# Optimization experiments

Hardware: AMD Instinct MI355X
Metric: run time of the kernel (lower is better)

Reference implementation:

```python
"""Hybrid interleaved backbone block for a diffusion / flow-matching generator over latent tokens.

Inputs
  x      (BATCH, SEQ, D_MODEL)      noisy latent tokens on a grid GRID_W wide (row = t // GRID_W, col = t % GRID_W)
  c      (BATCH, D_MODEL)           per-sample conditioning (timestep embedding + pooled condition)
  ctx    (BATCH, CTX_LEN, D_MODEL)  context tokens (plain sequence, no grid, no position)
  c_ctx  (D_MODEL,)                 learned constant modulation vector for context tokens
  plus per-layer weights (leading axis = layer, or = use-count of a mixer type).
Output
  latent stream (BATCH, SEQ, D_MODEL) after DEPTH post-norm layers.

Layer i uses token mixer (i mod 4): 0 bidirectional RG-LRU recurrent block, 1 differential attention,
2 bidirectional chunkwise retention, 3 banded-window grouped-query attention with sink logits; every layer
is followed by a squared-ReLU MLP. Each sub-layer: x <- LayerNorm(alpha * x + gate * f(x * (1 + scale) + shift)).
Context tokens are an un-noised prefix sharing all weights, modulated by c_ctx, reading only context tokens;
latent tokens read all latent and all context tokens.
"""
import math
import jax, jax.numpy as jnp
from jax import lax

D_MODEL = 2048
BATCH = 4
SEQ = 2048
DEPTH = 4

GRID_W = 64
CTX_LEN = 256
N_MIXERS = 4
DEEPNORM_ALPHA = (2 * DEPTH) ** 0.25
DEEPNORM_BETA = (8 * DEPTH) ** -0.25
LN_EPS = 1e-5
ADA_CHUNKS = 6
D_FF = 4 * D_MODEL
BLOCK = 128
ROPE_BASE = 10000.0
NEG_INF = -1e30

LRU_WIDTH = D_MODEL
LRU_BLOCK_W = 256
LRU_BLOCKS = LRU_WIDTH // LRU_BLOCK_W
LRU_CONV_W = 4
LRU_C = 8.0

DIF_HEADS = 16
DIF_DH = 64
DIF_DV = 2 * DIF_DH

RET_HEADS = 8
RET_DK = D_MODEL // RET_HEADS
RET_DV = 2 * RET_DK
RET_CHUNK = 128

SWA_HEADS = 32
SWA_KV_HEADS = 8
SWA_GROUP = SWA_HEADS // SWA_KV_HEADS
SWA_DH = 64
WINDOW = 128

F32 = jnp.float32


def layer_norm(x, g, b):
    xf = x.astype(F32)
    mu = jnp.mean(xf, -1, keepdims=True)
    var = jnp.mean(jnp.square(xf - mu), -1, keepdims=True)
    y = (xf - mu) * lax.rsqrt(var + LN_EPS)
    return (y * g.astype(F32) + b.astype(F32)).astype(x.dtype)


def rms_norm(x, g=None):
    xf = x.astype(F32)
    y = xf * lax.rsqrt(jnp.mean(jnp.square(xf), -1, keepdims=True) + LN_EPS)
    if g is not None:
        y = y * g.astype(F32)
    return y.astype(x.dtype)


def axial_rope_tables(rows, head_dim):
    row = jnp.repeat(jnp.arange(rows, dtype=F32), GRID_W)
    col = jnp.tile(jnp.arange(GRID_W, dtype=F32), rows)
    half = head_dim // 2
    inv_freq = ROPE_BASE ** (-jnp.arange(0, half, 2, dtype=F32) / half)
    ang_r = row[:, None] * inv_freq[None, :]
    ang_c = col[:, None] * inv_freq[None, :]
    ang = jnp.concatenate([ang_r, ang_r, ang_c, ang_c], -1)
    return jnp.cos(ang), jnp.sin(ang)


def apply_rope(x, cos, sin):
    shape = (1, cos.shape[0]) + (1,) * (x.ndim - 3) + (cos.shape[1],)
    x1, x2, x3, x4 = jnp.split(x, 4, axis=-1)
    rot = jnp.concatenate([-x2, x1, -x4, x3], -1)
    return (x * cos.reshape(shape) + rot * sin.reshape(shape)).astype(x.dtype)


def squared_relu_mlp(u, w1, w2):
    return jnp.square(jax.nn.relu(u @ w1)) @ w2


def depthwise_conv_centred(x, w, b):
    k = w.shape[0]
    left = k // 2
    right = k - 1 - left
    y = lax.conv_general_dilated(x, w[:, None, :], (1,), [(left, right)],
                                 dimension_numbers=('NWC', 'WIO', 'NWC'),
                                 feature_group_count=x.shape[-1])
    return y + b


def block_diag(x, w):
    nb, bw, _ = w.shape
    xb = x.reshape(x.shape[:-1] + (nb, bw))
    return jnp.einsum('bsnc,ncd->bsnd', xb, w).reshape(x.shape)


def rglru_coeffs(xc, w_gate, b_gate, lam):
    r = jax.nn.sigmoid((block_diag(xc, w_gate[0]) + b_gate[0]).astype(F32))
    i = jax.nn.sigmoid((block_diag(xc, w_gate[1]) + b_gate[1]).astype(F32))
    log_a = -LRU_C * r * jax.nn.softplus(-lam.astype(F32))
    a = jnp.exp(log_a)
    b = jnp.sqrt(-jnp.expm1(2.0 * log_a)) * (i * xc.astype(F32))
    return a, b


def linear_scan(a, b, h0=None):
    def combine(left, right):
        return left[0] * right[0], right[0] * left[1] + right[1]
    a_cum, h = lax.associative_scan(combine, (a, b), axis=1)
    if h0 is not None:
        h = h + a_cum * h0[:, None, :]
    return h


def rglru_direction(x_c, x_l, w_gate, b_gate, lam, reverse):
    fl = (lambda t: jnp.flip(t, 1)) if reverse else (lambda t: t)
    a_c, b_c = rglru_coeffs(fl(x_c), w_gate, b_gate, lam)
    h_c = linear_scan(a_c, b_c)
    a_l, b_l = rglru_coeffs(fl(x_l), w_gate, b_gate, lam)
    h_l = linear_scan(a_l, b_l, h_c[:, -1])
    return fl(h_c), fl(h_l)


def rglru_mixer(u_lat, u_ctx, w_in, conv_w, conv_b, gate_w, gate_b, lam, w_out, ctx_out):
    def branches(u):
        gate_br, rec_br = jnp.split(u @ w_in, 2, -1)
        return jax.nn.gelu(gate_br), depthwise_conv_centred(rec_br, conv_w, conv_b)
    gate_c, x_c = branches(u_ctx)
    gate_l, x_l = branches(u_lat)
    hc_f, hl_f = rglru_direction(x_c, x_l, gate_w[0], gate_b[0], lam[0], False)
    hc_b, hl_b = rglru_direction(x_c, x_l, gate_w[1], gate_b[1], lam[1], True)
    y_lat = (gate_l * (hl_f + hl_b).astype(gate_l.dtype)) @ w_out
    if not ctx_out:
        return y_lat, None
    y_ctx = (gate_c * (hc_f + hc_b).astype(gate_c.dtype)) @ w_out
    return y_lat, y_ctx


def diff_attention_mixer(u_lat, u_ctx, w_qkv, lam, subln, w_out, cos, sin, layer_idx, ctx_out):
    B, S, _ = u_lat.shape
    scale = DIF_DH ** -0.5
    lam_init = 0.8 - 0.6 * math.exp(-0.3 * layer_idx)
    lam_full = (jnp.exp(jnp.sum(lam[0] * lam[1]).astype(F32))
                - jnp.exp(jnp.sum(lam[2] * lam[3]).astype(F32)) + lam_init)

    def proj(u):
        q, k, v = jnp.split(u @ w_qkv, 3, -1)
        n = u.shape[:2]
        return (q.reshape(n + (DIF_HEADS, 2, DIF_DH)), k.reshape(n + (DIF_HEADS, 2, DIF_DH)),
                v.reshape(n + (DIF_HEADS, DIF_DV)))

    q_l, k_l, v_l = proj(u_lat)
    q_c, k_c, v_c = proj(u_ctx)
    q_l = apply_rope(q_l, cos, sin)
    k_l = apply_rope(k_l, cos, sin)
    k_all = jnp.concatenate([k_l, k_c], 1)
    v_all = jnp.concatenate([v_l, v_c], 1)

    def attend(q, k, v):
        s = jnp.einsum('bqhmd,bkhmd->bhmqk', q, k).astype(F32) * scale
        p = jax.nn.softmax(s, -1)
        attn = p[:, :, 0] - lam_full * p[:, :, 1]
        return jnp.einsum('bhqk,bkhe->bqhe', attn.astype(v.dtype), v)

    def finish(o):
        o = rms_norm(o, subln) * (1.0 - lam_init)
        return o.reshape(o.shape[:2] + (DIF_HEADS * DIF_DV,)) @ w_out

    nb = S // BLOCK
    q_blocks = jnp.moveaxis(q_l.reshape(B, nb, BLOCK, DIF_HEADS, 2, DIF_DH), 1, 0)
    o = lax.map(lambda qb: attend(qb, k_all, v_all), q_blocks)
    y_lat = finish(jnp.moveaxis(o, 0, 1).reshape(B, S, DIF_HEADS, DIF_DV))
    if not ctx_out:
        return y_lat, None
    y_ctx = finish(attend(q_c, k_c, v_c))
    return y_lat, y_ctx


def retention_log_decays():
    log_gf = jnp.log1p(-jnp.exp2(-5.0 - jnp.arange(RET_HEADS, dtype=F32)))
    return log_gf, log_gf[::-1]


def retention_intra(q, k, v, log_gf, log_gb):
    C = q.shape[2]
    idx = jnp.arange(C)
    rel = (idx[:, None] - idx[None, :]).astype(F32)
    lg = jnp.where(rel[None] >= 0, log_gf[:, None, None], log_gb[:, None, None])
    decay = jnp.exp(jnp.abs(rel)[None] * lg)
    s = jnp.einsum('bnihd,bnjhd->bnhij', q, k) * decay
    return jnp.einsum('bnhij,bnjhe->bnihe', s, v)


def retention_inter(q, k, v, log_g, state0=None):
    B, N, C, H, dk = q.shape
    dv = v.shape[-1]
    pos = jnp.arange(C, dtype=F32)[:, None]
    q_dec = jnp.exp((pos + 1.0) * log_g)
    k_dec = jnp.exp((C - 1.0 - pos) * log_g)
    c_dec = jnp.exp(C * log_g)[:, None, None]
    if state0 is None:
        state0 = jnp.zeros((B, H, dk, dv), F32)

    def step(R, xs):
        qc, kc, vc = xs
        out = jnp.einsum('bihd,bhde->bihe', qc * q_dec[:, :, None], R)
        R = c_dec * R + jnp.einsum('bjhd,bjhe->bhde', kc * k_dec[:, :, None], vc)
        return R, out

    R, out = lax.scan(step, state0, (jnp.moveaxis(q, 1, 0), jnp.moveaxis(k, 1, 0), jnp.moveaxis(v, 1, 0)))
    return jnp.moveaxis(out, 0, 1), R


def retention_mixer(u_lat, u_ctx, w_qkvg, w_out, ctx_out):
    log_gf, log_gb = retention_log_decays()

    def proj(u):
        q, k, v, g = jnp.split(u @ w_qkvg, [D_MODEL, 2 * D_MODEL, 2 * D_MODEL + RET_HEADS * RET_DV], -1)
        n = u.shape[:2]
        q = q.reshape(n + (RET_HEADS, RET_DK)).astype(F32) * (RET_DK ** -0.5)
        k = k.reshape(n + (RET_HEADS, RET_DK)).astype(F32)
        v = v.reshape(n + (RET_HEADS, RET_DV)).astype(F32)
        return q, k, v, g

    def chunks(t):
        return t.reshape((t.shape[0], t.shape[1] // RET_CHUNK, RET_CHUNK) + t.shape[2:])

    def unchunk(t):
        return t.reshape((t.shape[0], t.shape[1] * t.shape[2]) + t.shape[3:])

    def rev(t):
        return jnp.flip(t, 1)

    def finish(q, k, v, g, inter_f, inter_b):
        B, S = q.shape[:2]
        o = unchunk(retention_intra(chunks(q), chunks(k), chunks(v), log_gf, log_gb) + inter_f) + rev(unchunk(inter_b))
        o = rms_norm(o).reshape(B, S, RET_HEADS * RET_DV)
        return (jax.nn.silu(g) * o.astype(g.dtype)) @ w_out

    q_c, k_c, v_c, g_c = proj(u_ctx)
    q_l, k_l, v_l, g_l = proj(u_lat)
    inter_cf, s_f = retention_inter(chunks(q_c), chunks(k_c), chunks(v_c), log_gf)
    inter_cb, s_b = retention_inter(chunks(rev(q_c)), chunks(rev(k_c)), chunks(rev(v_c)), log_gb)
    inter_lf, _ = retention_inter(chunks(q_l), chunks(k_l), chunks(v_l), log_gf, s_f)
    inter_lb, _ = retention_inter(chunks(rev(q_l)), chunks(rev(k_l)), chunks(rev(v_l)), log_gb, s_b)
    y_lat = finish(q_l, k_l, v_l, g_l, inter_lf, inter_lb)
    if not ctx_out:
        return y_lat, None
    y_ctx = finish(q_c, k_c, v_c, g_c, inter_cf, inter_cb)
    return y_lat, y_ctx


def window_gqa_mixer(u_lat, u_ctx, w_qkv, sink, w_out, cos, sin, ctx_out):
    B, S, _ = u_lat.shape
    L = u_ctx.shape[1]
    scale = SWA_DH ** -0.5

    def proj(u):
        q, k, v = jnp.split(u @ w_qkv, [SWA_HEADS * SWA_DH, (SWA_HEADS + SWA_KV_HEADS) * SWA_DH], -1)
        n = u.shape[:2]
        return (q.reshape(n + (SWA_KV_HEADS, SWA_GROUP, SWA_DH)), k.reshape(n + (SWA_KV_HEADS, SWA_DH)),
                v.reshape(n + (SWA_KV_HEADS, SWA_DH)))

    q_l, k_l, v_l = proj(u_lat)
    q_c, k_c, v_c = proj(u_ctx)
    q_l = apply_rope(q_l, cos, sin)
    k_l = apply_rope(k_l, cos, sin)
    sink_hg = sink.astype(F32).reshape(SWA_KV_HEADS, SWA_GROUP)

    def softmax_with_sink(s):
        col = jnp.broadcast_to(sink_hg[None, :, :, None, None], s.shape[:-1] + (1,))
        return jax.nn.softmax(jnp.concatenate([s, col], -1), -1)[..., :-1]

    span = BLOCK + 2 * WINDOW
    k_pad = jnp.pad(k_l, ((0, 0), (WINDOW, WINDOW), (0, 0), (0, 0)))
    v_pad = jnp.pad(v_l, ((0, 0), (WINDOW, WINDOW), (0, 0), (0, 0)))
    rel = (jnp.arange(span)[None, :] - WINDOW) - jnp.arange(BLOCK)[:, None]
    band = jnp.abs(rel) <= WINDOW

    def block(n):
        start = n * BLOCK
        qb = lax.dynamic_slice_in_dim(q_l, start, BLOCK, 1)
        kb = lax.dynamic_slice_in_dim(k_pad, start, span, 1)
        vb = lax.dynamic_slice_in_dim(v_pad, start, span, 1)
        kpos = start - WINDOW + jnp.arange(span)
        valid = band & ((kpos >= 0) & (kpos < S))[None, :]
        s_win = jnp.where(valid, jnp.einsum('bqhgd,bshd->bhgqs', qb, kb).astype(F32) * scale, NEG_INF)
        s_ctx = jnp.einsum('bqhgd,bchd->bhgqc', qb, k_c).astype(F32) * scale
        p = softmax_with_sink(jnp.concatenate([s_win, s_ctx], -1)).astype(vb.dtype)
        return (jnp.einsum('bhgqs,bshd->bqhgd', p[..., :span], vb)
                + jnp.einsum('bhgqc,bchd->bqhgd', p[..., span:], v_c))

    o = lax.map(block, jnp.arange(S // BLOCK))
    y_lat = jnp.moveaxis(o, 0, 1).reshape(B, S, SWA_HEADS * SWA_DH) @ w_out
    if not ctx_out:
        return y_lat, None
    s_cc = jnp.einsum('bqhgd,bchd->bhgqc', q_c, k_c).astype(F32) * scale
    o_c = jnp.einsum('bhgqc,bchd->bqhgd', softmax_with_sink(s_cc).astype(v_c.dtype), v_c)
    y_ctx = o_c.reshape(B, L, SWA_HEADS * SWA_DH) @ w_out
    return y_lat, y_ctx


def setup_inputs(seed: int = 0) -> dict:
    key = jax.random.key(seed)
    ks = iter(jax.random.split(key, 32))
    D = D_MODEL

    def nrm(shape, scale):
        return jax.random.normal(next(ks), shape, F32) * scale

    def uses(kind):
        return len(range(kind, DEPTH, N_MIXERS))

    def lru_lambda_init(shape):
        a = jax.random.uniform(next(ks), shape, F32, 0.9, 0.999) ** (1.0 / LRU_C)
        return jnp.log(a) - jnp.log1p(-a)

    nA, nB, nC, nD = uses(0), uses(1), uses(2), uses(3)
    beta = DEEPNORM_BETA
    inputs = {}
    inputs['x'] = nrm((BATCH, SEQ, D), 1.0)
    inputs['c'] = nrm((BATCH, D), 1.0)
    inputs['ctx'] = nrm((BATCH, CTX_LEN, D), 1.0)
    inputs['c_ctx'] = nrm((D,), 1.0)
    inputs['ada_w'] = nrm((DEPTH, D, ADA_CHUNKS * D), 0.5 * D ** -0.5)
    inputs['ada_b'] = nrm((DEPTH, ADA_CHUNKS * D), 0.02)
    inputs['ln_g'] = 1.0 + nrm((DEPTH, 2, D), 0.02)
    inputs['ln_b'] = nrm((DEPTH, 2, D), 0.02)
    inputs['mlp_w1'] = nrm((DEPTH, D, D_FF), D ** -0.5)
    inputs['mlp_w2'] = nrm((DEPTH, D_FF, D), beta * D_FF ** -0.5)
    inputs['lru_w_in'] = nrm((nA, D, 2 * LRU_WIDTH), D ** -0.5)
    inputs['lru_conv_w'] = nrm((nA, LRU_CONV_W, LRU_WIDTH), LRU_CONV_W ** -0.5)
    inputs['lru_conv_b'] = nrm((nA, LRU_WIDTH), 0.02)
    inputs['lru_gate_w'] = nrm((nA, 2, 2, LRU_BLOCKS, LRU_BLOCK_W, LRU_BLOCK_W), LRU_BLOCK_W ** -0.5)
    inputs['lru_gate_b'] = nrm((nA, 2, 2, LRU_WIDTH), 0.02)
    inputs['lru_lambda'] = lru_lambda_init((nA, 2, LRU_WIDTH))
    inputs['lru_w_out'] = nrm((nA, LRU_WIDTH, D), beta * LRU_WIDTH ** -0.5)
    inputs['dif_w_qkv'] = nrm((nB, D, 3 * DIF_HEADS * DIF_DV), D ** -0.5)
    inputs['dif_lambda'] = nrm((nB, 4, DIF_DH), 0.1)
    inputs['dif_subln'] = 1.0 + nrm((nB, DIF_DV), 0.02)
    inputs['dif_w_out'] = nrm((nB, DIF_HEADS * DIF_DV, D), beta * (DIF_HEADS * DIF_DV) ** -0.5)
    inputs['ret_w_qkvg'] = nrm((nC, D, 2 * D + 2 * RET_HEADS * RET_DV), D ** -0.5)
    inputs['ret_w_out'] = nrm((nC, RET_HEADS * RET_DV, D), beta * (RET_HEADS * RET_DV) ** -0.5)
    inputs['swa_w_qkv'] = nrm((nD, D, (SWA_HEADS + 2 * SWA_KV_HEADS) * SWA_DH), D ** -0.5)
    inputs['swa_sink'] = nrm((nD, SWA_HEADS), 0.5)
    inputs['swa_w_out'] = nrm((nD, SWA_HEADS * SWA_DH, D), beta * (SWA_HEADS * SWA_DH) ** -0.5)
    return inputs


def reference(x, c, ctx, c_ctx, ada_w, ada_b, ln_g, ln_b, mlp_w1, mlp_w2,
              lru_w_in, lru_conv_w, lru_conv_b, lru_gate_w, lru_gate_b, lru_lambda, lru_w_out,
              dif_w_qkv, dif_lambda, dif_subln, dif_w_out,
              ret_w_qkvg, ret_w_out,
              swa_w_qkv, swa_sink, swa_w_out):
    ROWS = x.shape[1] // GRID_W
    cos_d, sin_d = axial_rope_tables(ROWS, DIF_DH)
    cos_w, sin_w = axial_rope_tables(ROWS, SWA_DH)
    h = x
    hc = ctx
    for i in range(DEPTH):
        kind, j = i % N_MIXERS, i // N_MIXERS
        ctx_out = i < DEPTH - 1
        m = jax.nn.silu(c) @ ada_w[i] + ada_b[i]
        mc = jax.nn.silu(c_ctx) @ ada_w[i] + ada_b[i]
        sh1, sc1, g1, sh2, sc2, g2 = jnp.split(m[:, None, :], ADA_CHUNKS, -1)
        csh1, csc1, cg1, csh2, csc2, cg2 = jnp.split(mc, ADA_CHUNKS, -1)
        u_l = h * (1 + sc1) + sh1
        u_c = hc * (1 + csc1) + csh1
        if kind == 0:
            y_l, y_c = rglru_mixer(u_l, u_c, lru_w_in[j], lru_conv_w[j], lru_conv_b[j], lru_gate_w[j],
                                   lru_gate_b[j], lru_lambda[j], lru_w_out[j], ctx_out)
        elif kind == 1:
            y_l, y_c = diff_attention_mixer(u_l, u_c, dif_w_qkv[j], dif_lambda[j], dif_subln[j], dif_w_out[j],
                                            cos_d, sin_d, i, ctx_out)
        elif kind == 2:
            y_l, y_c = retention_mixer(u_l, u_c, ret_w_qkvg[j], ret_w_out[j], ctx_out)
        else:
            y_l, y_c = window_gqa_mixer(u_l, u_c, swa_w_qkv[j], swa_sink[j], swa_w_out[j], cos_w, sin_w, ctx_out)
        h = layer_norm(DEEPNORM_ALPHA * h + g1 * y_l, ln_g[i, 0], ln_b[i, 0])
        f_l = squared_relu_mlp(h * (1 + sc2) + sh2, mlp_w1[i], mlp_w2[i])
        h = layer_norm(DEEPNORM_ALPHA * h + g2 * f_l, ln_g[i, 1], ln_b[i, 1])
        if ctx_out:
            hc = layer_norm(DEEPNORM_ALPHA * hc + cg1 * y_c, ln_g[i, 0], ln_b[i, 0])
            f_c = squared_relu_mlp(hc * (1 + csc2) + csh2, mlp_w1[i], mlp_w2[i])
            hc = layer_norm(DEEPNORM_ALPHA * hc + cg2 * f_c, ln_g[i, 1], ln_b[i, 1])
    return h
```

## Files before the change

### kernel.hip

```cpp
#include <hip/hip_runtime.h>
#include <cstdio>
#include <cstdint>

#ifndef MK_MULTI
#define MK_MULTI 0
#endif

#define LAS __attribute__((address_space(3)))
#define GAS __attribute__((address_space(1)))
typedef unsigned short bf16_t;
typedef short bf16x8 __attribute__((ext_vector_type(8)));
typedef float f32x4 __attribute__((ext_vector_type(4)));
typedef float f32x2 __attribute__((ext_vector_type(2)));
typedef float f32x16 __attribute__((ext_vector_type(16)));
typedef unsigned u32x4 __attribute__((ext_vector_type(4)));
typedef unsigned u32x2 __attribute__((ext_vector_type(2)));

constexpr int D = 2048, NB = 4, SEQ = 2048, CTX = 256, DEPTH = 4, FF = 8192;
constexpr int RL = NB * SEQ, RC = NB * CTX, R = RL + RC;
constexpr int NTOK = SEQ + CTX;
constexpr float LN_EPS = 1e-5f;
constexpr float ALPHA = 1.681792830507429f;
constexpr float LOG2E = 1.4426950408889634f;
constexpr int MODW = 6 * D;

constexpr size_t MiB = (size_t)1 << 20;
constexpr size_t WS_CTL = 0, CTL_BYTES = 1 * MiB;
constexpr size_t WS_MOD = 1 * MiB;
constexpr size_t WS_SP = 2 * MiB;
constexpr size_t WS_PART = 3 * MiB;
constexpr size_t WS_W = 11 * MiB;
constexpr size_t W_LRU_IN = WS_W, W_LRU_G = WS_W + 16 * MiB, W_LRU_OUT = WS_W + 20 * MiB, W_DIF_QKV = WS_W + 28 * MiB, W_DIF_OUT = WS_W + 52 * MiB,
                 W_RET_QKVG = WS_W + 60 * MiB, W_RET_OUT = WS_W + 108 * MiB, W_SWA_QKV = WS_W + 124 * MiB, W_SWA_OUT = WS_W + 136 * MiB,
                 W_MLP1 = WS_W + 144 * MiB, W_MLP2 = WS_W + 272 * MiB;
constexpr size_t WS_H = 411 * MiB, WS_T = 483 * MiB, WS_U = 555 * MiB, WS_X = 591 * MiB;
constexpr size_t X_ACT = WS_X;
constexpr size_t X_GG = WS_X, X_REC = WS_X + 36 * MiB, X_XCB = WS_X + 108 * MiB, X_XCF = WS_X + 144 * MiB, X_AB = WS_X + 216 * MiB, X_BB = WS_X + 360 * MiB,
                 X_CARRY = WS_X + 504 * MiB, X_YIN = WS_X + 512 * MiB;
constexpr size_t X_Q1 = WS_X, X_K1 = WS_X + 36 * MiB, X_VT1 = WS_X + 72 * MiB, X_OD = WS_X + 108 * MiB, X_DO = WS_X + 252 * MiB;
constexpr size_t X_Q2 = WS_X, X_K2 = WS_X + 36 * MiB, X_KTF = WS_X + 72 * MiB, X_KTB = WS_X + 108 * MiB, X_A3 = WS_X + 144 * MiB, X_B3 = WS_X + 252 * MiB,
                 X_KVT = WS_X + 468 * MiB, X_O2 = X_KVT, X_RO = WS_X, X_SG = WS_T;
constexpr size_t X_Q3 = WS_X, X_K3 = WS_X + 36 * MiB, X_VT3 = WS_X + 48 * MiB, X_AO = WS_X + 60 * MiB;
constexpr size_t WS_END = WS_X + 756 * MiB;

__device__ __forceinline__ unsigned cvt_pk_bf16(float lo, float hi) { unsigned r; asm volatile("v_cvt_pk_bf16_f32 %0, %1, %2" : "=v"(r) : "v"(lo), "v"(hi)); return r; }
__device__ __forceinline__ bf16_t f2bf(float x) { return (bf16_t)(cvt_pk_bf16(x, 0.f) & 0xffffu); }
__device__ __forceinline__ u32x2 pk4(f32x4 v) { u32x2 w; w.x = cvt_pk_bf16(v[0], v[1]); w.y = cvt_pk_bf16(v[2], v[3]); return w; }
__device__ __forceinline__ float bf2f(bf16_t u) { return __uint_as_float(((unsigned)u) << 16); }
__device__ __forceinline__ float ex2(float x) { return __builtin_amdgcn_exp2f(x); }
__device__ __forceinline__ float rcpf(float x) { return __builtin_amdgcn_rcpf(x); }
__device__ __forceinline__ float sigmoidf(float x) { return rcpf(1.f + ex2(-x * LOG2E)); }
__device__ __forceinline__ float siluf(float x) { return x * sigmoidf(x); }
__device__ __forceinline__ float gelu_tanh(float x) { const float z = 0.7978845608028654f * (x + 0.044715f * x * x * x); return x * rcpf(1.f + ex2(-2.f * LOG2E * z)); }
__device__ __forceinline__ int mod_row(int row) { return row < RL ? (row >> 11) : 4; }
__device__ __forceinline__ float wave_sum(float v) {
#pragma unroll
    for (int o = 1; o < 64; o <<= 1) v += __shfl_xor(v, o);
    return v;
}
__device__ __forceinline__ float ret_log2g(int h) {
    const float x = ex2(-5.f - (float)h);
    const float s = x * (1.f + x * (0.5f + x * (1.f / 3.f + x * (0.25f + x * (0.2f + x * (1.f / 6.f + x * (1.f / 7.f)))))));
    return -s * LOG2E;
}

namespace pg8 {
constexpr int BM = 256, BK = 64, HALF = 128, HTB = HALF * BK * 2, STAGE_BYTES = 8 * HTB, NXCD = 8, WGM = 8;
__host__ __device__ __forceinline__ int lds_byte(int r, int c) { const int st = (r >> 4) * 2 + (c >> 5), rr = r & 15, cc = c & 31, ob = rr * 64 + cc * 2; return st * 1024 + (ob ^ (((ob >> 9) & 1) << 5)); }
__host__ __device__ __forceinline__ void stage_rc(int b, int& Rr, int& C) { const int st = b / 1024, sb = b % 1024, swz = sb ^ (((sb >> 9) & 1) << 5); Rr = (st >> 1) * 16 + swz / 64; C = (st & 1) * 32 + (swz % 64) / 2; }

struct Unit { const char* a; const char* b; int pm, pn; };

template <class Map> struct Order {
    int nM, nN, nwg, G, c; Map map;
    __device__ __forceinline__ void init(int nM_, int nN_, int G_, int c_, const Map& m) { nM = nM_; nN = nN_; nwg = nM_ * nN_; G = G_; c = c_; map = m; }
    __device__ __forceinline__ bool next(int i, Unit& u) const {
        const long Lx = (long)i * G + c; if (Lx >= nwg) return false;
        int wgid = (int)Lx; { const int q = nwg / NXCD, r = nwg % NXCD, xcd = wgid % NXCD, off = wgid / NXCD; wgid = (xcd < r ? xcd * (q + 1) : r * (q + 1) + (xcd - r) * q) + off; }
        const int nig = WGM * nN, gid = wgid / nig, fm = gid * WGM, gsz = (nM - fm) < WGM ? (nM - fm) : WGM;
        u.pm = fm + ((wgid % nig) % gsz); u.pn = (wgid % nig) / gsz; map(u); return true;
    }
};

template <class Epi, class Sched, bool ALIGN_EPI>
__device__ __forceinline__ void gemm_phase(LAS unsigned char* lds, const int tid, const int K, const int lda, const int ldb, const Sched& S, const Epi& E) {
    const int wid = __builtin_amdgcn_readfirstlane(tid >> 6), lane = tid & 63, wr = wid >> 2, wc = wid & 3, fr = lane & 15, fq = lane >> 4;
    const int nt = K / BK;
    unsigned voffA[2], voffB[2];
#pragma unroll
    for (int i = 0; i < 2; ++i) { int Rr, C; stage_rc(tid * 16 + i * 8192, Rr, C); voffA[i] = (unsigned)(Rr * lda + C) * 2u; voffB[i] = (unsigned)(Rr * ldb + C) * 2u; }
    const size_t kstep = (size_t)(BK * 2);
    const size_t hstepA = (size_t)HALF * lda * 2, hstepB = (size_t)HALF * ldb * 2;
    const unsigned ldsw = (unsigned)wid * 1024u;
    const int aoff = lds_byte(wr * 64 + fr, fq * 8), boff = lds_byte(wc * 32 + fr, fq * 8);
#define PG8_SA(b, h) (((b) * 2 + (h)) * HTB)
#define PG8_SB(b, h) ((4 + (b) * 2 + (h)) * HTB)
#define PG8_STAGE(bufoff, gbase, voff) do { _Pragma("unroll") for (int _i = 0; _i < 2; ++_i) \
        __builtin_amdgcn_global_load_lds((const unsigned*)((const char*)(gbase) + (voff)[_i]), (LAS unsigned*)(lds + (bufoff) + ldsw + _i * 8192), 16, 0, 0); } while (0)
#define PG8_LDA(dst, b, h) do { _Pragma("unroll") for (int m = 0; m < 4; ++m) _Pragma("unroll") for (int k = 0; k < 2; ++k) dst[m][k] = *(const LAS bf16x8*)(lds + PG8_SA(b, h) + aoff + m * 2048 + k * 1024); } while (0)
#define PG8_LDB(dst, b, h) do { _Pragma("unroll") for (int n = 0; n < 2; ++n) _Pragma("unroll") for (int k = 0; k < 2; ++k) dst[n][k] = *(const LAS bf16x8*)(lds + PG8_SB(b, h) + boff + n * 2048 + k * 1024); } while (0)
#define PG8_MMA(ai, bj, At, Bt) do { __builtin_amdgcn_s_setprio(1); _Pragma("unroll") for (int m = 0; m < 4; ++m) _Pragma("unroll") for (int n = 0; n < 2; ++n) _Pragma("unroll") for (int k = 0; k < 2; ++k) \
        acc[ai][bj][m][n] = __builtin_amdgcn_mfma_f32_16x16x32_bf16(Bt[n][k], At[m][k], acc[ai][bj][m][n], 0, 0, 0); __builtin_amdgcn_s_setprio(0); } while (0)
#define PG8_WAIT_V(n) asm volatile("s_waitcnt vmcnt(" #n ")" ::: "memory")
#define PG8_WAIT_L(n) asm volatile("s_waitcnt lgkmcnt(" #n ")" ::: "memory")
#define PG8_BAR __builtin_amdgcn_s_barrier()
#define PG8_SCHED __builtin_amdgcn_sched_barrier(0)
    Unit cur, nxt; int ui = 0;
    if (!S.next(0, cur)) return;
    f32x4 acc[2][2][4][2];
#pragma unroll
    for (int a = 0; a < 2; ++a)
#pragma unroll
        for (int b = 0; b < 2; ++b)
#pragma unroll
            for (int m = 0; m < 4; ++m)
#pragma unroll
                for (int n = 0; n < 2; ++n) acc[a][b][m][n] = (f32x4){0.f, 0.f, 0.f, 0.f};
    bf16x8 At[4][2], B0[2][2], B1[2][2];
    const char* cA = cur.a; const char* cB = cur.b;
    PG8_STAGE(PG8_SB(0, 0), cB, voffB); PG8_STAGE(PG8_SB(0, 1), cB + hstepB, voffB); PG8_STAGE(PG8_SA(0, 0), cA, voffA); PG8_STAGE(PG8_SA(0, 1), cA + hstepA, voffA);
    if (wr == 1) PG8_BAR;
    PG8_WAIT_V(2); PG8_BAR;
    PG8_STAGE(PG8_SB(1, 0), cB + kstep, voffB); PG8_STAGE(PG8_SA(1, 0), cA + kstep, voffA); PG8_STAGE(PG8_SB(1, 1), cB + hstepB + kstep, voffB);
    PG8_WAIT_V(6); PG8_BAR;
#pragma unroll 1
    for (;;) {
        const bool has_next = S.next(ui + 1, nxt);
        const char* nA = has_next ? nxt.a : cA; const char* nB = has_next ? nxt.b : cB;
#pragma unroll 1
        for (int t = 0; t < nt; t += 2) {
            const bool last = (t == nt - 2);
            const char* a1 = cA + (size_t)(t + 1) * kstep;
            const char* a2 = last ? nA : cA + (size_t)(t + 2) * kstep; const char* b2 = last ? nB : cB + (size_t)(t + 2) * kstep;
            const char* a3 = a2 + kstep; const char* b3 = b2 + kstep;
            PG8_LDB(B0, 0, 0); PG8_LDB(B1, 0, 1); PG8_SCHED; PG8_LDA(At, 0, 0); PG8_STAGE(PG8_SA(1, 1), a1 + hstepA, voffA);
            PG8_WAIT_V(8); PG8_WAIT_L(0); PG8_BAR; PG8_MMA(0, 0, At, B0); PG8_MMA(0, 1, At, B1); PG8_BAR; PG8_SCHED;
            PG8_LDA(At, 0, 1); PG8_STAGE(PG8_SB(0, 0), b2, voffB); PG8_STAGE(PG8_SB(0, 1), b2 + hstepB, voffB); PG8_STAGE(PG8_SA(0, 0), a2, voffA);
            PG8_WAIT_V(8); PG8_WAIT_L(0); PG8_BAR; PG8_MMA(1, 0, At, B0); PG8_MMA(1, 1, At, B1); PG8_BAR; PG8_SCHED;
            PG8_LDB(B0, 1, 0); PG8_LDB(B1, 1, 1); PG8_SCHED; PG8_LDA(At, 1, 0); PG8_STAGE(PG8_SA(0, 1), a2 + hstepA, voffA);
            PG8_WAIT_V(8); PG8_WAIT_L(0); PG8_BAR; PG8_MMA(0, 0, At, B0); PG8_MMA(0, 1, At, B1); PG8_BAR; PG8_SCHED;
            PG8_LDA(At, 1, 1); PG8_STAGE(PG8_SB(1, 0), b3, voffB); PG8_STAGE(PG8_SB(1, 1), b3 + hstepB, voffB); PG8_STAGE(PG8_SA(1, 0), a3, voffA);
            PG8_WAIT_V(8); PG8_WAIT_L(0); PG8_BAR; PG8_MMA(1, 0, At, B0); PG8_MMA(1, 1, At, B1); PG8_BAR; PG8_SCHED;
        }
        if constexpr (ALIGN_EPI) { if (wr == 0) PG8_BAR; }
        { int efr = fr, efq = fq, ewr = wr, ewc = wc; asm volatile("" : "+v"(efr), "+v"(efq), "+s"(ewr), "+s"(ewc));
          E(acc, cur, ewr, ewc, efr, efq); }
        if (!has_next) break;
#pragma unroll
        for (int a = 0; a < 2; ++a)
#pragma unroll
            for (int b = 0; b < 2; ++b)
#pragma unroll
                for (int m = 0; m < 4; ++m)
#pragma unroll
                    for (int n = 0; n < 2; ++n) acc[a][b][m][n] = (f32x4){0.f, 0.f, 0.f, 0.f};
        cur = nxt; cA = nA; cB = nB; ++ui;
        if constexpr (ALIGN_EPI) { if (wr == 1) PG8_BAR; }
    }
    PG8_WAIT_V(0);
    if constexpr (!ALIGN_EPI) { if (wr == 0) PG8_BAR; }
    PG8_BAR;
#undef PG8_SA
#undef PG8_SB
#undef PG8_STAGE
#undef PG8_LDA
#undef PG8_LDB
#undef PG8_MMA
#undef PG8_WAIT_V
#undef PG8_WAIT_L
#undef PG8_BAR
#undef PG8_SCHED
}
}
using pg8::Unit;
typedef f32x4 Acc[2][2][4][2];
#define EPI_ROWS(ai, m) _Pragma("unroll") for (int ai = 0; ai < 2; ++ai) _Pragma("unroll") for (int m = 0; m < 4; ++m)
#define EPI_COLS(bj, n) _Pragma("unroll") for (int bj = 0; bj < 2; ++bj) _Pragma("unroll") for (int n = 0; n < 2; ++n)

struct MapPlain { const char* A; const char* B; size_t astep, bstep;
    __device__ __forceinline__ void operator()(Unit& u) const { u.a = A + (size_t)u.pm * astep; u.b = B + (size_t)u.pn * bstep; } };
struct MapLruGate { const char* XC; const char* WG;
    __device__ __forceinline__ void operator()(Unit& u) const { const int blk = (u.pn >> 1) & 7; u.a = XC + ((size_t)u.pm * 256 * D + blk * 256) * 2; u.b = WG + (size_t)u.pn * 256 * 256 * 2; } };
struct MapRetS { const char* Q; const char* Kk;
    __device__ __forceinline__ void operator()(Unit& u) const { const size_t o = ((size_t)u.pm * 256 * D + u.pn * 256) * 2; u.a = Q + o; u.b = Kk + o; } };
struct MapRetKV { const char* B3; const char* KTf; const char* KTb;
    __device__ __forceinline__ void operator()(Unit& u) const { const int half = u.pn & 1, dir = (u.pn >> 1) & 1, h = u.pn >> 2; const size_t ph = (size_t)u.pm * 8 + h;
        u.a = B3 + ((ph * 512 + half * 256) * 768 + 512) * 2; u.b = (dir ? KTb : KTf) + ph * 256 * 256 * 2; } };
struct MapRetOut { const char* A3; const char* B3;
    __device__ __forceinline__ void operator()(Unit& u) const { const int half = u.pn & 1, h = u.pn >> 1; const size_t ph = (size_t)u.pm * 8 + h;
        u.a = A3 + ((size_t)u.pm * 256 * 8 + h) * 768 * 2; u.b = B3 + (ph * 512 + half * 256) * 768 * 2; } };

struct EpiResid {
    const float* H; float* T; const float* gate;
    __device__ __forceinline__ void operator()(const Acc& acc, const Unit& u, int wr, int wc, int fr, int fq) const {
        EPI_ROWS(ai, m) { const int row = u.pm * 256 + ai * 128 + wr * 64 + m * 16 + fr; const float* gp = gate + (size_t)mod_row(row) * MODW;
            EPI_COLS(bj, n) { const int col = u.pn * 256 + bj * 128 + wc * 32 + n * 16 + fq * 4; const size_t o = (size_t)row * D + col;
                const f32x4 h = *(const f32x4*)(H + o), g = *(const f32x4*)(gp + col); *(f32x4*)(T + o) = h * ALPHA + g * acc[ai][bj][m][n]; }
            asm volatile("" ::: "memory"); }
    }
};
struct EpiMlpUp {
    bf16_t* O;
    __device__ __forceinline__ void operator()(const Acc& acc, const Unit& u, int wr, int wc, int fr, int fq) const {
        EPI_ROWS(ai, m) { const int row = u.pm * 256 + ai * 128 + wr * 64 + m * 16 + fr;
            EPI_COLS(bj, n) { const int col = u.pn * 256 + bj * 128 + wc * 32 + n * 16 + fq * 4; f32x4 v = acc[ai][bj][m][n];
#pragma unroll
                for (int j = 0; j < 4; ++j) { const float r = fmaxf(v[j], 0.f); v[j] = r * r; }
                *(u32x2*)(O + (size_t)row * FF + col) = pk4(v); } }
    }
};
struct EpiLruIn {
    bf16_t* GG; float* REC;
    __device__ __forceinline__ void operator()(const Acc& acc, const Unit& u, int wr, int wc, int fr, int fq) const {
        const bool isg = u.pn < 8;
        EPI_ROWS(ai, m) { const int row = u.pm * 256 + ai * 128 + wr * 64 + m * 16 + fr;
            EPI_COLS(bj, n) { const int col = (u.pn & 7) * 256 + bj * 128 + wc * 32 + n * 16 + fq * 4; f32x4 v = acc[ai][bj][m][n];
                if (isg) {
#pragma unroll
                    for (int j = 0; j < 4; ++j) v[j] = gelu_tanh(v[j]);
                    *(u32x2*)(GG + (size_t)row * D + col) = pk4(v);
                } else *(f32x4*)(REC + (size_t)row * D + col) = v; } }
    }
};
struct EpiLruGate {
    const float* XCF; const float* gb; const float* SP; float* AB; float* BB;
    __device__ __forceinline__ void operator()(const Acc& acc, const Unit& u, int wr, int wc, int fr, int fq) const {
        const int half = u.pn & 1, blk = (u.pn >> 1) & 7, dir = u.pn >> 4;
        EPI_ROWS(ai, m) { const int row = u.pm * 256 + ai * 128 + wr * 64 + m * 16 + fr;
#pragma unroll
            for (int n = 0; n < 2; ++n) { const int ch = blk * 256 + half * 128 + wc * 32 + n * 16 + fq * 4;
                const f32x4 br = *(const f32x4*)(gb + (dir * 2 + 0) * D + ch), bi = *(const f32x4*)(gb + (dir * 2 + 1) * D + ch), sp = *(const f32x4*)(SP + dir * D + ch);
                const f32x4 xc = *(const f32x4*)(XCF + (size_t)row * D + ch); const f32x4 rp = acc[ai][0][m][n] + br, ip = acc[ai][1][m][n] + bi; f32x4 av, bv;
#pragma unroll
                for (int j = 0; j < 4; ++j) { const float r = sigmoidf(rp[j]), ig = sigmoidf(ip[j]); const float la = sp[j] * r; const float a = ex2(la * LOG2E); const float y = 2.f * la;
                    const float om = (y > -0.1f) ? -(y * (1.f + y * (0.5f + y * (1.f / 6.f + y * (1.f / 24.f + y * (1.f / 120.f)))))) : (1.f - ex2(y * LOG2E));
                    av[j] = a; bv[j] = sqrtf(fmaxf(om, 0.f)) * ig * xc[j]; }
                const size_t o = ((size_t)dir * R + row) * D + ch; *(f32x4*)(AB + o) = av; *(f32x4*)(BB + o) = bv; }
            asm volatile("" ::: "memory"); }
    }
};
struct EpiQKV {
    bf16_t* Q; bf16_t* K; bf16_t* VT; int kcols, vshift, vheads;
    __device__ __forceinline__ void operator()(const Acc& acc, const Unit& u, int wr, int wc, int fr, int fq) const {
        const int col0 = u.pn * 256; const int type = col0 < D ? 0 : (col0 < D + kcols ? 1 : 2);
        if (type < 2) {
            float revf[4];
#pragma unroll
            for (int j = 0; j < 4; ++j) revf[j] = ex2(-(float)(fq * 4 + j) * (13.287712379549449f / 16.f)) * 0.15915494309189535f;
            const float qs = type == 0 ? 0.125f * LOG2E : 1.f;
            EPI_ROWS(ai, m) { const int row = u.pm * 256 + ai * 128 + wr * 64 + m * 16 + fr; const bool lat = row < RL; const int t = row & (SEQ - 1);
                const float pos = (wc & 1) ? (float)(t & 63) : (float)(t >> 6);
                float cs[4], sn[4];
#pragma unroll
                for (int j = 0; j < 4; ++j) { const float rv = pos * revf[j]; cs[j] = lat ? __builtin_amdgcn_cosf(rv) : 1.f; sn[j] = lat ? __builtin_amdgcn_sinf(rv) : 0.f; }
#pragma unroll
                for (int bj = 0; bj < 2; ++bj) { const f32x4 x0 = acc[ai][bj][m][0], x1 = acc[ai][bj][m][1]; f32x4 y0, y1;
#pragma unroll
                    for (int j = 0; j < 4; ++j) { y0[j] = (x0[j] * cs[j] - x1[j] * sn[j]) * qs; y1[j] = (x1[j] * cs[j] + x0[j] * sn[j]) * qs; }
                    const int col = col0 + bj * 128 + wc * 32 + fq * 4;
                    if (type == 0) { bf16_t* p = Q + (size_t)row * D + col; *(u32x2*)p = pk4(y0); *(u32x2*)(p + 16) = pk4(y1); }
                    else { bf16_t* p = K + (size_t)row * kcols + (col - D); *(u32x2*)p = pk4(y0); *(u32x2*)(p + 16) = pk4(y1); } } }
        } else {
            EPI_ROWS(ai, m) { const int row = u.pm * 256 + ai * 128 + wr * 64 + m * 16 + fr; const bool lat = row < RL;
                const int b = lat ? (row >> 11) : ((row - RL) >> 8), tk = lat ? (row & (SEQ - 1)) : (SEQ + ((row - RL) & (CTX - 1)));
                EPI_COLS(bj, n) { const int vc = col0 - D - kcols + bj * 128 + wc * 32 + n * 16 + fq * 4; const int hh = vc >> vshift, e = vc & ((1 << vshift) - 1);
                    bf16_t* p = VT + ((size_t)(b * vheads + hh) * (1 << vshift) + e) * NTOK + tk; const f32x4 v = acc[ai][bj][m][n];
#pragma unroll
                    for (int j = 0; j < 4; ++j) p[(size_t)j * NTOK] = f2bf(v[j]); } }
        }
    }
};
struct EpiRetQKVG {
    bf16_t* Q2; bf16_t* K2; bf16_t* KTf; bf16_t* KTb; bf16_t* A3; bf16_t* B3; bf16_t* SG;
    __device__ __forceinline__ void operator()(const Acc& acc, const Unit& u, int wr, int wc, int fr, int fq) const {
        const int pn = u.pn;
        if (pn < 8) { const int h = pn; const float lgf = ret_log2g(h), lgb = ret_log2g(7 - h);
            EPI_ROWS(ai, m) { const int pos = ai * 128 + wr * 64 + m * 16 + fr; const int row = u.pm * 256 + pos; const float df = ex2((float)(pos + 1) * lgf), db = ex2((float)(256 - pos) * lgb);
                EPI_COLS(bj, n) { const int d = bj * 128 + wc * 32 + n * 16 + fq * 4; const f32x4 q = acc[ai][bj][m][n] * 0.0625f;
                    *(u32x2*)(Q2 + (size_t)row * D + h * 256 + d) = pk4(q); bf16_t* ap = A3 + ((size_t)row * 8 + h) * 768 + d;
                    *(u32x2*)ap = pk4(q * df); *(u32x2*)(ap + 256) = pk4(q * db); } }
        } else if (pn < 16) { const int h = pn - 8; const float lgf = ret_log2g(h), lgb = ret_log2g(7 - h);
            EPI_ROWS(ai, m) { const int pos = ai * 128 + wr * 64 + m * 16 + fr; const int row = u.pm * 256 + pos; const float df = ex2((float)(255 - pos) * lgf), db = ex2((float)pos * lgb);
                EPI_COLS(bj, n) { const int d = bj * 128 + wc * 32 + n * 16 + fq * 4; const f32x4 k = acc[ai][bj][m][n];
                    *(u32x2*)(K2 + (size_t)row * D + h * 256 + d) = pk4(k); const size_t to = (((size_t)u.pm * 8 + h) * 256 + d) * 256 + pos;
#pragma unroll
                    for (int j = 0; j < 4; ++j) { KTf[to + j * 256] = f2bf(k[j] * df); KTb[to + j * 256] = f2bf(k[j] * db); } } }
        } else if (pn < 32) { const int h = (pn - 16) >> 1, half = (pn - 16) & 1;
            EPI_ROWS(ai, m) { const int pos = ai * 128 + wr * 64 + m * 16 + fr;
                EPI_COLS(bj, n) { const int e = half * 256 + bj * 128 + wc * 32 + n * 16 + fq * 4; const f32x4 v = acc[ai][bj][m][n];
                    bf16_t* p = B3 + (((size_t)u.pm * 8 + h) * 512 + e) * 768 + 512 + pos;
#pragma unroll
                    for (int j = 0; j < 4; ++j) p[j * 768] = f2bf(v[j]); } }
        } else {
            EPI_ROWS(ai, m) { const int row = u.pm * 256 + ai * 128 + wr * 64 + m * 16 + fr;
                EPI_COLS(bj, n) { const int col = (pn - 32) * 256 + bj * 128 + wc * 32 + n * 16 + fq * 4; f32x4 v = acc[ai][bj][m][n];
#pragma unroll
                    for (int j = 0; j < 4; ++j) v[j] = siluf(v[j]);
                    *(u32x2*)(SG + (size_t)row * 4096 + col) = pk4(v); } }
        }
    }
};
struct EpiRetS {
    bf16_t* A3;
    __device__ __forceinline__ void operator()(const Acc& acc, const Unit& u, int wr, int wc, int fr, int fq) const {
        const int h = u.pn; const float lgf = ret_log2g(h), lgb = ret_log2g(7 - h);
        EPI_ROWS(ai, m) { const int i = ai * 128 + wr * 64 + m * 16 + fr; const int row = u.pm * 256 + i;
            EPI_COLS(bj, n) { const int j0 = bj * 128 + wc * 32 + n * 16 + fq * 4; f32x4 v = acc[ai][bj][m][n];
#pragma unroll
                for (int j = 0; j < 4; ++j) { const int rel = i - (j0 + j); v[j] *= rel >= 0 ? ex2((float)rel * lgf) : ex2((float)(-rel) * lgb); }
                *(u32x2*)(A3 + ((size_t)row * 8 + h) * 768 + 512 + j0) = pk4(v); } }
    }
};
struct EpiRetKV {
    float* KVT;
    __device__ __forceinline__ void operator()(const Acc& acc, const Unit& u, int wr, int wc, int fr, int fq) const {
        const int half = u.pn & 1, hd = u.pn >> 1;
        float* base = KVT + (((size_t)u.pm * 16 + hd) * 512 + half * 256) * 256;
        EPI_ROWS(ai, m) { const int r = ai * 128 + wr * 64 + m * 16 + fr;
            EPI_COLS(bj, n) { const int c = bj * 128 + wc * 32 + n * 16 + fq * 4; *(f32x4*)(base + (size_t)r * 256 + c) = acc[ai][bj][m][n]; } }
    }
};
struct EpiRetOut {
    float* O2;
    __device__ __forceinline__ void operator()(const Acc& acc, const Unit& u, int wr, int wc, int fr, int fq) const {
        EPI_ROWS(ai, m) { const int row = u.pm * 256 + ai * 128 + wr * 64 + m * 16 + fr;
            EPI_COLS(bj, n) { const int c = u.pn * 256 + bj * 128 + wc * 32 + n * 16 + fq * 4; *(f32x4*)(O2 + (size_t)row * 4096 + c) = acc[ai][bj][m][n]; } }
    }
};

template <int DV, bool OUTBF>
__device__ __forceinline__ void attn_unit(LAS unsigned char* lds, const int tid, const bf16_t* q, int ldq, const bf16_t* k0, const bf16_t* k1, int ldk,
                                          const bf16_t* vt0, const bf16_t* vt1, int ldvt, int nt0, int nt1, bool band, int qpos0, int kpos0,
                                          bool has_sink, float sink_l2, void* o, int ldo) {
    constexpr int KT_BYTES = 64 * 144, VT_BYTES = DV * 136, BUF = KT_BYTES + VT_BYTES, NV = DV / 64, NDV = DV / 32;
    const int lane = tid & 63, w = tid >> 6, c32 = lane & 31, hi = lane >> 5, srow = tid >> 3, sch = tid & 7;
    bf16x8 qf[4];
#pragma unroll
    for (int ks = 0; ks < 4; ++ks) qf[ks] = *(const bf16x8*)(q + (size_t)(32 * w + c32) * ldq + ks * 16 + hi * 8);
    f32x16 oacc[NDV];
#pragma unroll
    for (int i = 0; i < NDV; ++i)
#pragma unroll
        for (int r = 0; r < 16; ++r) oacc[i][r] = 0.f;
    float m_run = -1e30f, l_run = 0.f;
    const int ntile = nt0 + nt1;
    u32x4 kreg, vreg[NV];
    { const bf16_t* kp = nt0 > 0 ? k0 : k1; const bf16_t* vp = nt0 > 0 ? vt0 : vt1;
      kreg = *(const u32x4*)(kp + (size_t)srow * ldk + sch * 8);
#pragma unroll
      for (int i = 0; i < NV; ++i) vreg[i] = *(const u32x4*)(vp + (size_t)(srow + 64 * i) * ldvt + sch * 8); }
#pragma unroll 1
    for (int t = 0; t < ntile; ++t) {
        LAS unsigned char* kb = lds + (t & 1) * BUF; LAS unsigned char* vb = kb + KT_BYTES;
        *(LAS u32x4*)(kb + srow * 144 + sch * 16) = kreg;
#pragma unroll
        for (int i = 0; i < NV; ++i) { LAS unsigned char* p = vb + (srow + 64 * i) * 136 + sch * 16; *(LAS u32x2*)p = (u32x2){vreg[i].x, vreg[i].y}; *(LAS u32x2*)(p + 8) = (u32x2){vreg[i].z, vreg[i].w}; }
        __syncthreads();
        if (t + 1 < ntile) { const int t1 = t + 1; const bf16_t* kp = t1 < nt0 ? k0 + (size_t)(t1 * 64) * ldk : k1 + (size_t)((t1 - nt0) * 64) * ldk;
            const bf16_t* vp = t1 < nt0 ? vt0 + t1 * 64 : vt1 + (t1 - nt0) * 64;
            kreg = *(const u32x4*)(kp + (size_t)srow * ldk + sch * 8);
#pragma unroll
            for (int i = 0; i < NV; ++i) vreg[i] = *(const u32x4*)(vp + (size_t)(srow + 64 * i) * ldvt + sch * 8); }
        f32x16 sacc[2];
#pragma unroll
        for (int a = 0; a < 2; ++a) {
#pragma unroll
            for (int r = 0; r < 16; ++r) sacc[a][r] = 0.f;
#pragma unroll
            for (int ks = 0; ks < 4; ++ks) { const bf16x8 kf = *(const LAS bf16x8*)(kb + (32 * a + c32) * 144 + ks * 32 + hi * 16); sacc[a] = __builtin_amdgcn_mfma_f32_32x32x16_bf16(kf, qf[ks], sacc[a], 0, 0, 0); }
        }
        if (band && t < nt0) { const int qp = qpos0 + 32 * w + c32;
#pragma unroll
            for (int a = 0; a < 2; ++a)
#pragma unroll
                for (int r = 0; r < 16; ++r) { const int kp = kpos0 + t * 64 + 32 * a + (r & 3) + 8 * (r >> 2) + 4 * hi; const int dlt = kp - qp; if (dlt > 128 || dlt < -128) sacc[a][r] = -INFINITY; } }
        float mx = -INFINITY;
#pragma unroll
        for (int a = 0; a < 2; ++a)
#pragma unroll
            for (int r = 0; r < 16; ++r) mx = fmaxf(mx, sacc[a][r]);
        mx = fmaxf(mx, __shfl_xor(mx, 32));
        const float mnew = fmaxf(m_run, mx), alpha = ex2(m_run - mnew); m_run = mnew;
        float ls = 0.f;
#pragma unroll
        for (int a = 0; a < 2; ++a)
#pragma unroll
            for (int r = 0; r < 16; ++r) { const float p = ex2(sacc[a][r] - mnew); sacc[a][r] = p; ls += p; }
        l_run = l_run * alpha + ls;
#pragma unroll
        for (int i = 0; i < NDV; ++i)
#pragma unroll
            for (int r = 0; r < 16; ++r) oacc[i][r] *= alpha;
        bf16x8 pf[4];
#pragma unroll
        for (int a = 0; a < 2; ++a)
#pragma unroll
            for (int jj = 0; jj < 2; ++jj) { u32x4 wv; wv.x = cvt_pk_bf16(sacc[a][8 * jj + 0], sacc[a][8 * jj + 1]); wv.y = cvt_pk_bf16(sacc[a][8 * jj + 2], sacc[a][8 * jj + 3]);
                wv.z = cvt_pk_bf16(sacc[a][8 * jj + 4], sacc[a][8 * jj + 5]); wv.w = cvt_pk_bf16(sacc[a][8 * jj + 6], sacc[a][8 * jj + 7]); pf[2 * a + jj] = __builtin_bit_cast(bf16x8, wv); }
#pragma unroll
        for (int i = 0; i < NDV; ++i)
#pragma unroll
            for (int j = 0; j < 4; ++j) { const LAS unsigned char* p = vb + (32 * i + c32) * 136 + (16 * j + 4 * hi) * 2; const u32x2 lo = *(const LAS u32x2*)p, hh = *(const LAS u32x2*)(p + 16);
                const u32x4 wv = (u32x4){lo.x, lo.y, hh.x, hh.y}; oacc[i] = __builtin_amdgcn_mfma_f32_32x32x16_bf16(__builtin_bit_cast(bf16x8, wv), pf[j], oacc[i], 0, 0, 0); }
    }
    float lt = l_run + __shfl_xor(l_run, 32);
    if (has_sink) lt += ex2(sink_l2 - m_run);
    const float inv = 1.f / lt;
    const int row = 32 * w + c32;
#pragma unroll
    for (int i = 0; i < NDV; ++i)
#pragma unroll
        for (int g = 0; g < 4; ++g) { const int col = 32 * i + 8 * g + 4 * hi; const f32x4 v = (f32x4){oacc[i][4 * g], oacc[i][4 * g + 1], oacc[i][4 * g + 2], oacc[i][4 * g + 3]} * inv;
            if (OUTBF) *(u32x2*)((bf16_t*)o + (size_t)row * ldo + col) = pk4(v); else *(f32x4*)((float*)o + (size_t)row * ldo + col) = v; }
    __syncthreads();
}

#define XB_TMO      128
#define XB_XCNT(j)  (256  + 64 * (j))
#define XB_XSUB(j)  (1280 + 64 * (j))
#define XB_XGEN(j)  (2304 + 64 * (j))
#define XB_TOP      3328
#define XB_TOPGEN   3392
#define XCD_BAR_WORDS 3456
#define XB_SPIN_CAP (1u << 18)
__device__ __forceinline__ unsigned xb_ld(unsigned* p)              { return __hip_atomic_load(p, __ATOMIC_RELAXED, __HIP_MEMORY_SCOPE_AGENT); }
__device__ __forceinline__ unsigned xb_add(unsigned* p, unsigned v) { return __hip_atomic_fetch_add(p, v, __ATOMIC_RELAXED, __HIP_MEMORY_SCOPE_AGENT); }
__device__ __forceinline__ unsigned xb_xcc_id() { return (unsigned)__builtin_amdgcn_s_getreg((3 << 11) | 20) & 0xFu; }
#define XB_SPIN(cond, bar) do { unsigned _sp = 0; while (cond) { __builtin_amdgcn_s_sleep(1); \
    if ((++_sp & 255u) == 0u) { if (xb_ld(&(bar)[XB_TMO])) break; if (_sp > XB_SPIN_CAP) { atomicAdd(&(bar)[XB_TMO], 1u); break; } } } } while (0)
struct XcdBarrier { unsigned* bar; unsigned x; volatile LAS unsigned* st; };
__device__ __forceinline__ XcdBarrier xcd_barrier_post(unsigned* bar, volatile LAS unsigned* st) {
    XcdBarrier b; b.bar = bar; b.x = xb_xcc_id(); b.st = st;
    if (threadIdx.x == 0) (void)xb_add(&bar[XB_XCNT(b.x)], 1u);
    return b;
}
__device__ __forceinline__ void xcd_barrier_complete(unsigned* bar, unsigned x, unsigned& nloc, unsigned& nx) {
    const unsigned G = gridDim.x * gridDim.y * gridDim.z;
    unsigned sum, cnt, mine, sp = 0u;
    for (;;) {
        sum = 0u; cnt = 0u; mine = 0u;
#pragma unroll
        for (unsigned j = 0; j < 16; ++j) { const unsigned c = xb_ld(&bar[XB_XCNT(j)]); sum += c; cnt += (c > 0u) ? 1u : 0u; mine = (j == x) ? c : mine; }
        if (sum == G) break;
        __builtin_amdgcn_s_sleep(1);
        if ((++sp & 255u) == 0u) { if (xb_ld(&bar[XB_TMO])) break; if (sp > XB_SPIN_CAP) { atomicAdd(&bar[XB_TMO], 1u); break; } }
    }
    nloc = mine > 0u ? mine : 1u; nx = cnt > 0u ? cnt : 1u;
}
__device__ __forceinline__ void xcd_barrier(const XcdBarrier& b) {
    asm volatile("s_waitcnt vmcnt(0)" ::: "memory");
    __syncthreads();
    if (threadIdx.x == 0) {
        unsigned* bar = b.bar;
        __builtin_amdgcn_s_waitcnt(0);
        unsigned nloc = b.st[0], nx = b.st[1];
        if (nloc == 0u) { xcd_barrier_complete(bar, b.x, nloc, nx); b.st[0] = nloc; b.st[1] = nx; }
        const unsigned old = xb_add(&bar[XB_XSUB(b.x)], 1u);
        const unsigned gen = old / nloc;
        if (old + 1u == (gen + 1u) * nloc) {
            __builtin_amdgcn_fence(__ATOMIC_RELEASE, "agent");
            asm volatile("s_waitcnt vmcnt(0)" ::: "memory");
            const unsigned og = xb_add(&bar[XB_TOP], 1u);
            const unsigned tg = og / nx;
            if (og + 1u == (tg + 1u) * nx) xb_add(&bar[XB_TOPGEN], 1u);
            else XB_SPIN(xb_ld(&bar[XB_TOPGEN]) == tg, bar);
            __builtin_amdgcn_fence(__ATOMIC_ACQUIRE, "agent");
            xb_add(&bar[XB_XGEN(b.x)], 1u);
            asm volatile("s_waitcnt vmcnt(0)" ::: "memory");
        } else {
            XB_SPIN(xb_ld(&bar[XB_XGEN(b.x)]) == gen, bar);
            __builtin_amdgcn_fence(__ATOMIC_ACQUIRE, "agent");
            asm volatile("s_waitcnt vmcnt(0)" ::: "memory");
        }
    }
    __syncthreads();
}

constexpr int NWAVES = 8, NTHR = 512;
constexpr int RING_BYTES = 131072, MISC_OFF = RING_BYTES + 320, LDS_BYTES = 147456;
constexpr int CW_BAR = 4096;
constexpr int NPHASE = 3 + 12 * DEPTH;

struct Args { const float* in[26]; float* out; unsigned char* ws; int ph_lo, ph_hi; };
enum { I_X = 0, I_C, I_CTX, I_CCTX, I_ADAW, I_ADAB, I_LNG, I_LNB, I_W1, I_W2, I_LIN, I_LCW, I_LCB, I_LGW, I_LGB, I_LLAM, I_LOUT, I_DQKV, I_DLAM, I_DSUB, I_DOUT, I_RQKVG, I_ROUT, I_SQKV, I_SSINK, I_SOUT };

__device__ __forceinline__ unsigned pk2(float lo, float hi) { return cvt_pk_bf16(lo, hi); }
__device__ __forceinline__ void tr_item(const float* W, int ldw, bf16_t* WT, int ldt, int k0, int n0, LAS float* scr, int lane) {
#pragma unroll 8
    for (int i = 0; i < 32; ++i) { const int kk = 2 * i + (lane >> 5); scr[kk * 33 + (lane & 31)] = W[(size_t)(k0 + kk) * ldw + n0 + (lane & 31)]; }
    asm volatile("s_waitcnt lgkmcnt(0)" ::: "memory");
    const int c = lane & 7;
#pragma unroll
    for (int j = 0; j < 4; ++j) { const int n = (lane >> 3) + 8 * j; const LAS float* s = scr + (8 * c) * 33 + n;
        u32x4 o; o.x = pk2(s[0 * 33], s[1 * 33]); o.y = pk2(s[2 * 33], s[3 * 33]); o.z = pk2(s[4 * 33], s[5 * 33]); o.w = pk2(s[6 * 33], s[7 * 33]);
        *(u32x4*)(WT + (size_t)(n0 + n) * ldt + k0 + 8 * c) = o; }
    asm volatile("s_waitcnt lgkmcnt(0)" ::: "memory");
}
__device__ __forceinline__ void tr_job(const float* W, int K, int N, bf16_t* WT, LAS float* scr, int lane, int gw, int NGW, int& base) {
    const int nblk = N / 32, nitems = (K / 64) * nblk;
    for (int it = ((gw - base) % NGW + NGW) % NGW; it < nitems; it += NGW) tr_item(W, N, WT, K, 64 * (it / nblk), 32 * (it % nblk), scr, lane);
    base += nitems;
}

__device__ __forceinline__ unsigned char* launder_ptr(unsigned char* p) { unsigned long long w = (unsigned long long)p; unsigned l = (unsigned)w, h = (unsigned)(w >> 32);
    asm volatile("" : "+v"(l), "+v"(h)); l = __builtin_amdgcn_readfirstlane(l); h = __builtin_amdgcn_readfirstlane(h); return (unsigned char*)(((unsigned long long)h << 32) | l); }
__device__ __forceinline__ const float* input_ptr(const Args& a, int k) { asm volatile("" : "+v"(k)); k = __builtin_amdgcn_readfirstlane(k); return a.in[k]; }
#define PHFN __device__ __forceinline__
PHFN void ph_lru_in(LAS unsigned char* lds, const int tid, unsigned char* ws, int G, int bid) {
    pg8::Order<MapPlain> S; S.init(R / 256, 16, G, bid, MapPlain{(const char*)(ws + WS_U), (const char*)(ws + W_LRU_IN), (size_t)256 * D * 2, (size_t)256 * D * 2});
    EpiLruIn E{(bf16_t*)(ws + X_GG), (float*)(ws + X_REC)};
    pg8::gemm_phase<EpiLruIn, pg8::Order<MapPlain>, true>(lds, tid, D, D, D, S, E);
}
PHFN void ph_lru_gate(LAS unsigned char* lds, const int tid, unsigned char* ws, const float* gb, int G, int bid) {
    pg8::Order<MapLruGate> S; S.init(R / 256, 32, G, bid, MapLruGate{(const char*)(ws + X_XCB), (const char*)(ws + W_LRU_G)});
    EpiLruGate E{(const float*)(ws + X_XCF), gb, (const float*)(ws + WS_SP), (float*)(ws + X_AB), (float*)(ws + X_BB)};
    pg8::gemm_phase<EpiLruGate, pg8::Order<MapLruGate>, true>(lds, tid, 256, D, 256, S, E);
}
PHFN void ph_qkv(LAS unsigned char* lds, const int tid, unsigned char* ws, int swa, int G, int bid) {
    pg8::Order<MapPlain> S; S.init(R / 256, swa ? 12 : 24, G, bid, MapPlain{(const char*)(ws + WS_U), (const char*)(ws + (swa ? W_SWA_QKV : W_DIF_QKV)), (size_t)256 * D * 2, (size_t)256 * D * 2});
    EpiQKV E{(bf16_t*)(ws + X_Q1), (bf16_t*)(ws + X_K1), (bf16_t*)(ws + (swa ? X_VT3 : X_VT1)), swa ? 512 : 2048, swa ? 6 : 7, swa ? 8 : 16};
    pg8::gemm_phase<EpiQKV, pg8::Order<MapPlain>, true>(lds, tid, D, D, D, S, E);
}
PHFN void ph_ret_qkvg(LAS unsigned char* lds, const int tid, unsigned char* ws, int G, int bid) {
    pg8::Order<MapPlain> S; S.init(R / 256, 48, G, bid, MapPlain{(const char*)(ws + WS_U), (const char*)(ws + W_RET_QKVG), (size_t)256 * D * 2, (size_t)256 * D * 2});
    EpiRetQKVG E{(bf16_t*)(ws + X_Q2), (bf16_t*)(ws + X_K2), (bf16_t*)(ws + X_KTF), (bf16_t*)(ws + X_KTB), (bf16_t*)(ws + X_A3), (bf16_t*)(ws + X_B3), (bf16_t*)(ws + X_SG)};
    pg8::gemm_phase<EpiRetQKVG, pg8::Order<MapPlain>, true>(lds, tid, D, D, D, S, E);
}
PHFN void ph_ret_s(LAS unsigned char* lds, const int tid, unsigned char* ws, int G, int bid) {
    pg8::Order<MapRetS> S; S.init(R / 256, 8, G, bid, MapRetS{(const char*)(ws + X_Q2), (const char*)(ws + X_K2)});
    EpiRetS E{(bf16_t*)(ws + X_A3)};
    pg8::gemm_phase<EpiRetS, pg8::Order<MapRetS>, true>(lds, tid, 256, D, D, S, E);
}
PHFN void ph_ret_kv(LAS unsigned char* lds, const int tid, unsigned char* ws, int G, int bid) {
    pg8::Order<MapRetKV> S; S.init(R / 256, 32, G, bid, MapRetKV{(const char*)(ws + X_B3), (const char*)(ws + X_KTF), (const char*)(ws + X_KTB)});
    EpiRetKV E{(float*)(ws + X_KVT)};
    pg8::gemm_phase<EpiRetKV, pg8::Order<MapRetKV>, true>(lds, tid, 256, 768, 256, S, E);
}
PHFN void ph_ret_out(LAS unsigned char* lds, const int tid, unsigned char* ws, int G, int bid) {
    pg8::Order<MapRetOut> S; S.init(R / 256, 16, G, bid, MapRetOut{(const char*)(ws + X_A3), (const char*)(ws + X_B3)});
    EpiRetOut E{(float*)(ws + X_O2)};
    pg8::gemm_phase<EpiRetOut, pg8::Order<MapRetOut>, true>(lds, tid, 768, 8 * 768, 768, S, E);
}
template <int K> PHFN void ph_resid(LAS unsigned char* lds, const int tid, unsigned char* ws, const bf16_t* A, const bf16_t* W, int nrows, const float* gate, int G, int bid) {
    pg8::Order<MapPlain> S; S.init(nrows / 256, 8, G, bid, MapPlain{(const char*)A, (const char*)W, (size_t)256 * K * 2, (size_t)256 * K * 2});
    EpiResid E{(const float*)(ws + WS_H), (float*)(ws + WS_T), gate};
    pg8::gemm_phase<EpiResid, pg8::Order<MapPlain>, true>(lds, tid, K, K, K, S, E);
}
PHFN void ph_up(LAS unsigned char* lds, const int tid, unsigned char* ws, int layer, int nrows, int G, int bid) {
    pg8::Order<MapPlain> S; S.init(nrows / 256, FF / 256, G, bid, MapPlain{(const char*)(ws + WS_U), (const char*)(ws + W_MLP1) + (size_t)layer * D * FF * 2, (size_t)256 * D * 2, (size_t)256 * D * 2});
    EpiMlpUp E{(bf16_t*)(ws + X_ACT)};
    pg8::gemm_phase<EpiMlpUp, pg8::Order<MapPlain>, true>(lds, tid, D, D, D, S, E);
}
PHFN void ph_attn_dif(LAS unsigned char* lds, const int tid, unsigned char* ws, int G, int bid) {
    const bf16_t* Q1 = (const bf16_t*)(ws + X_Q1); const bf16_t* K1 = (const bf16_t*)(ws + X_K1); const bf16_t* VT1 = (const bf16_t*)(ws + X_VT1); float* OD = (float*)(ws + X_OD);
#pragma unroll 1
    for (int u = bid; u < 1152; u += G) {
        int b, h, mm, qrow, nt0;
        if (u < 1024) { const int qb = u & 7; mm = (u >> 3) & 1; h = (u >> 4) & 15; b = u >> 8; qrow = b * SEQ + qb * 256; nt0 = 32; }
        else { const int v = u - 1024; mm = v & 1; h = (v >> 1) & 15; b = v >> 5; qrow = RL + b * CTX; nt0 = 0; }
        const int hc = h * 128 + mm * 64;
        const bf16_t* vt = VT1 + ((size_t)(b * 16 + h) * 128) * NTOK;
        attn_unit<128, false>(lds, tid, Q1 + (size_t)qrow * D + hc, D, K1 + (size_t)(b * SEQ) * D + hc, K1 + (size_t)(RL + b * CTX) * D + hc, D,
                              vt, vt + SEQ, NTOK, nt0, 4, false, 0, 0, false, 0.f, OD + (size_t)mm * R * D + (size_t)qrow * D + h * 128, D);
    }
}
PHFN void ph_attn_swa(LAS unsigned char* lds, const int tid, unsigned char* ws, const float* sink, int G, int bid) {
    const bf16_t* Q3 = (const bf16_t*)(ws + X_Q3); const bf16_t* K3 = (const bf16_t*)(ws + X_K3); const bf16_t* VT3 = (const bf16_t*)(ws + X_VT3); bf16_t* AO = (bf16_t*)(ws + X_AO);
#pragma unroll 1
    for (int u = bid; u < 1024; u += G) {
        const int qb = u & 7, hq = (u >> 3) & 31, b = u >> 8, kvh = hq >> 2; const int qrow = b * SEQ + qb * 256;
        const int klo = qb * 256 - 128 < 0 ? 0 : qb * 256 - 128, khi = qb * 256 + 384 > SEQ ? SEQ : qb * 256 + 384;
        const bf16_t* vt = VT3 + ((size_t)(b * 8 + kvh) * 64) * NTOK;
        attn_unit<64, true>(lds, tid, Q3 + (size_t)qrow * D + hq * 64, D, K3 + (size_t)(b * SEQ + klo) * 512 + kvh * 64, K3 + (size_t)(RL + b * CTX) * 512 + kvh * 64, 512,
                            vt + klo, vt + SEQ, NTOK, (khi - klo) / 64, 4, true, qb * 256, klo, true, sink[hq] * LOG2E, AO + (size_t)qrow * D + hq * 64, D);
    }
}

__global__ void __launch_bounds__(NTHR, 2) fwd(Args args) {
    extern __shared__ __attribute__((aligned(16))) unsigned char lds_raw[];
    LAS unsigned char* lds = (LAS unsigned char*)lds_raw;
    for (int u = threadIdx.x; u < (LDS_BYTES - RING_BYTES) / 4; u += NTHR) ((LAS unsigned*)(lds + RING_BYTES))[u] = 0u;
    __syncthreads();
    (void)xcd_barrier_post((unsigned*)(args.ws + WS_CTL) + CW_BAR, (volatile LAS unsigned*)(lds + MISC_OFF) + 8);
#ifdef PH_TEST
    const int lo = PH_TEST, hi = PH_TEST + 1;
#else
    const int lo = args.ph_lo, hi = args.ph_hi;
#endif
#define IN(k) (lo <= (k) && (k) < hi)
#define PH_BEGIN() int tid = threadIdx.x, bid = blockIdx.x, G = gridDim.x; unsigned char* ws = launder_ptr(args.ws); \
    asm volatile("" : "+v"(tid), "+v"(bid), "+v"(G)); bid = __builtin_amdgcn_readfirstlane(bid); G = __builtin_amdgcn_readfirstlane(G); \
    const int lane = tid & 63, wave = __builtin_amdgcn_readfirstlane(tid >> 6); \
    const int gw = bid * NWAVES + wave, NGW = G * NWAVES; const size_t gtid = (size_t)bid * NTHR + tid, NGT = (size_t)G * NTHR; \
    (void)lane; (void)wave; (void)gw; (void)NGW; (void)gtid; (void)NGT; \
    float* MOD = (float*)(ws + WS_MOD); float* SP = (float*)(ws + WS_SP); float* PART = (float*)(ws + WS_PART); \
    float* Hs = (float*)(ws + WS_H); float* Ts = (float*)(ws + WS_T); bf16_t* Us = (bf16_t*)(ws + WS_U); \
    (void)MOD; (void)SP; (void)PART; (void)Hs; (void)Ts; (void)Us;
#define INP(k) input_ptr(args, (k))
#define SEAM(k) do { if ((k) + 1 < hi) { unsigned char* wsb = launder_ptr(args.ws); XcdBarrier bar; bar.bar = (unsigned*)(wsb + WS_CTL) + CW_BAR; bar.x = xb_xcc_id(); \
    bar.st = (volatile LAS unsigned*)(lds + MISC_OFF) + 8; xcd_barrier(bar); } } while (0)

    if (IN(0)) { PH_BEGIN();
        LAS float* sl = (LAS float*)(lds + 81920);
        for (int i = tid; i < 5 * D; i += NTHR) { const int r = i >> 11, k = i & (D - 1); const float v = r < 4 ? INP(I_C)[r * D + k] : INP(I_CCTX)[k]; sl[i] = siluf(v); }
        __syncthreads();
        for (int task = gw; task < 4 * 8 * 48; task += NGW) {
            const int cc = task % 48, ks = (task / 48) & 7, l = task / 384; const int n0 = cc * 256 + lane * 4;
            const float* wp = INP(I_ADAW) + ((size_t)l * D + ks * 256) * MODW + n0;
            f32x4 a0 = {0, 0, 0, 0}, a1 = a0, a2 = a0, a3 = a0, a4 = a0;
#pragma unroll 8
            for (int k = 0; k < 256; ++k) { const f32x4 wv = *(const f32x4*)(wp + (size_t)k * MODW); const int kk = ks * 256 + k;
                a0 += wv * sl[kk]; a1 += wv * sl[D + kk]; a2 += wv * sl[2 * D + kk]; a3 += wv * sl[3 * D + kk]; a4 += wv * sl[4 * D + kk]; }
            float* pp = PART + ((size_t)(ks * 4 + l) * 5) * MODW + n0;
            *(f32x4*)(pp) = a0; *(f32x4*)(pp + MODW) = a1; *(f32x4*)(pp + 2 * MODW) = a2; *(f32x4*)(pp + 3 * MODW) = a3; *(f32x4*)(pp + 4 * MODW) = a4;
        }
        LAS float* scr = (LAS float*)(lds + wave * 8448);
        int base = 0;
        tr_job(INP(I_LIN), D, 4096, (bf16_t*)(ws + W_LRU_IN), scr, lane, gw, NGW, base);
        {
            const int nitems = 64 * 16;
            for (int it = ((gw - base) % NGW + NGW) % NGW; it < nitems; it += NGW) { const int sb = it >> 4, kb = (it >> 2) & 3, nb = it & 3;
                const int half = sb & 1, blk = (sb >> 1) & 7, g = (sb >> 4) & 1, dir = sb >> 5;
                const float* src = INP(I_LGW) + (size_t)(((dir * 2 + g) * 8 + blk)) * 65536 + half * 128;
                bf16_t* dst = (bf16_t*)(ws + W_LRU_G) + ((size_t)(((dir * 8 + blk) * 2 + half) * 256 + g * 128)) * 256;
                tr_item(src, 256, dst, 256, 64 * kb, 32 * nb, scr, lane); }
            base += nitems;
        }
        tr_job(INP(I_LOUT), D, D, (bf16_t*)(ws + W_LRU_OUT), scr, lane, gw, NGW, base);
        tr_job(INP(I_DQKV), D, 6144, (bf16_t*)(ws + W_DIF_QKV), scr, lane, gw, NGW, base);
        tr_job(INP(I_DOUT), D, D, (bf16_t*)(ws + W_DIF_OUT), scr, lane, gw, NGW, base);
        tr_job(INP(I_RQKVG), D, 12288, (bf16_t*)(ws + W_RET_QKVG), scr, lane, gw, NGW, base);
        tr_job(INP(I_ROUT), 4096, D, (bf16_t*)(ws + W_RET_OUT), scr, lane, gw, NGW, base);
        tr_job(INP(I_SQKV), D, 3072, (bf16_t*)(ws + W_SWA_QKV), scr, lane, gw, NGW, base);
        tr_job(INP(I_SOUT), D, D, (bf16_t*)(ws + W_SWA_OUT), scr, lane, gw, NGW, base);
#pragma unroll 1
        for (int l = 0; l < DEPTH; ++l) {
            tr_job(INP(I_W1) + (size_t)l * D * FF, D, FF, (bf16_t*)(ws + W_MLP1) + (size_t)l * D * FF, scr, lane, gw, NGW, base);
            tr_job(INP(I_W2) + (size_t)l * D * FF, FF, D, (bf16_t*)(ws + W_MLP2) + (size_t)l * D * FF, scr, lane, gw, NGW, base);
        }
        __syncthreads();
        SEAM(0);
    }
    if (IN(1)) { PH_BEGIN();
        for (size_t i = gtid; i < (size_t)4 * 5 * MODW; i += NGT) { const int n = (int)(i % MODW); const int l = (int)(i / (5 * MODW));
            float s = INP(I_ADAB)[l * MODW + n];
#pragma unroll
            for (int ks = 0; ks < 8; ++ks) s += PART[(size_t)ks * 4 * 5 * MODW + i];
            MOD[i] = s; }
        for (size_t i = gtid; i < 2 * D; i += NGT) { const float lam = INP(I_LLAM)[i]; const float x = ex2(-lam * LOG2E);
            const float sp = x < 0.05f ? x * (1.f + x * (-0.5f + x * (1.f / 3.f + x * (-0.25f + x * (0.2f - x * (1.f / 6.f)))))) : logf(1.f + x);
            SP[i] = -8.f * sp; }
        SEAM(1);
    }
    if (IN(2)) { PH_BEGIN();
        for (size_t i = gtid; i < (size_t)R * (D / 4); i += NGT) { const int row = (int)(i >> 9), c4 = (int)(i & 511) * 4;
            const f32x4 v = row < RL ? *(const f32x4*)(INP(I_X) + (size_t)row * D + c4) : *(const f32x4*)(INP(I_CTX) + (size_t)(row - RL) * D + c4);
            const float* mp = MOD + (size_t)mod_row(row) * MODW; const f32x4 sh = *(const f32x4*)(mp + c4), sc = *(const f32x4*)(mp + D + c4);
            *(f32x4*)(Hs + (size_t)row * D + c4) = v; *(u32x2*)(Us + (size_t)row * D + c4) = pk4(v * (sc + 1.f) + sh); }
        SEAM(2);
    }

#pragma unroll 1
    for (int layer = 0; layer < DEPTH; ++layer) {
        const int Lb = 3 + 12 * layer;
        const int nrows = layer == DEPTH - 1 ? RL : R;
#define LAYER_VARS() const float* modl = MOD + (size_t)layer * 5 * MODW; (void)modl; \
        const bf16_t* YIN = (const bf16_t*)(ws + (layer == 0 ? X_YIN : layer == 1 ? X_DO : layer == 2 ? X_RO : X_AO)); (void)YIN; \
        const bf16_t* WOUT = (const bf16_t*)(ws + (layer == 0 ? W_LRU_OUT : layer == 1 ? W_DIF_OUT : layer == 2 ? W_RET_OUT : W_SWA_OUT)); (void)WOUT;

        if (layer == 0) {
#define LRU_VARS() bf16_t* GG = (bf16_t*)(ws + X_GG); float* REC = (float*)(ws + X_REC); bf16_t* XCB = (bf16_t*)(ws + X_XCB); float* XCF = (float*)(ws + X_XCF); \
            float* AB = (float*)(ws + X_AB); float* BB = (float*)(ws + X_BB); float* CAR = (float*)(ws + X_CARRY); bf16_t* YO = (bf16_t*)(ws + X_YIN); \
            (void)GG; (void)REC; (void)XCB; (void)XCF; (void)AB; (void)BB; (void)CAR; (void)YO;
            if (IN(Lb + 0)) { PH_BEGIN(); ph_lru_in(lds, tid, ws, G, bid); SEAM(Lb + 0); }
            if (IN(Lb + 1)) { PH_BEGIN(); LRU_VARS();
                const float* cw = INP(I_LCW); const float* cb = INP(I_LCB);
                for (size_t i = gtid; i < (size_t)R * (D / 4); i += NGT) { const int row = (int)(i >> 9), c4 = (int)(i & 511) * 4;
                    const int t = row < RL ? (row & (SEQ - 1)) : ((row - RL) & (CTX - 1)), len = row < RL ? SEQ : CTX;
                    f32x4 a = *(const f32x4*)(cb + c4);
#pragma unroll
                    for (int k = 0; k < 4; ++k) { const int tt = t + k - 2; if (tt >= 0 && tt < len) a += *(const f32x4*)(cw + k * D + c4) * *(const f32x4*)(REC + (size_t)(row + k - 2) * D + c4); }
                    *(f32x4*)(XCF + (size_t)row * D + c4) = a; *(u32x2*)(XCB + (size_t)row * D + c4) = pk4(a); }
                SEAM(Lb + 1);
            }
            if (IN(Lb + 2)) { PH_BEGIN(); ph_lru_gate(lds, tid, ws, INP(I_LGB), G, bid); SEAM(Lb + 2); }
            if (IN(Lb + 3)) { PH_BEGIN(); LRU_VARS();
                for (int task = gw; task < 2 * 4 * 36 * 32; task += NGW) {
                    const int g = task & 31, c = (task >> 5) % 36, b = ((task >> 5) / 36) & 3, dir = (task >> 5) / 144; const int ch = g * 64 + lane;
                    int row0, stp;
                    if (dir == 0) { row0 = c < 4 ? RL + b * CTX + 64 * c : b * SEQ + 64 * (c - 4); stp = 1; }
                    else { row0 = c < 4 ? RL + b * CTX + 255 - 64 * c : b * SEQ + 2047 - 64 * (c - 4); stp = -1; }
                    const float* ap = AB + ((size_t)dir * R + row0) * D + ch; const float* bp = BB + ((size_t)dir * R + row0) * D + ch; const long st = (long)stp * D;
                    float pa = 1.f, h = 0.f;
#pragma unroll 8
                    for (int s = 0; s < 64; ++s) { const float a = ap[s * st], bb = bp[s * st]; pa *= a; h = a * h + bb; }
                    float* cp = CAR + (((size_t)(dir * 4 + b) * 36 + c) * 2) * D + ch; cp[0] = pa; cp[D] = h;
                }
                SEAM(Lb + 3);
            }
            if (IN(Lb + 4)) { PH_BEGIN(); LRU_VARS();
                LAS float* hf = (LAS float*)(lds + wave * 16384);
                for (int task = gw; task < 4 * 36 * 32; task += NGW) {
                    const int g = task & 31, n = (task >> 5) % 36, b = (task >> 5) / 36; const int ch = g * 64 + lane;
                    const int rowa = n < 4 ? RL + b * CTX + 64 * n : b * SEQ + 64 * (n - 4);
                    const int cf = n, cbk = n < 4 ? 3 - n : 4 + (31 - (n - 4));
                    float h = 0.f;
                    { const float* cp = CAR + ((size_t)(0 * 4 + b) * 36 * 2) * D + ch; for (int c = 0; c < cf; ++c) h = cp[(size_t)(c * 2) * D] * h + cp[(size_t)(c * 2 + 1) * D]; }
                    { const float* ap = AB + ((size_t)rowa) * D + ch; const float* bp = BB + ((size_t)rowa) * D + ch;
#pragma unroll 8
                      for (int s = 0; s < 64; ++s) { h = ap[(size_t)s * D] * h + bp[(size_t)s * D]; hf[s * 64 + lane] = h; } }
                    h = 0.f;
                    { const float* cp = CAR + ((size_t)(1 * 4 + b) * 36 * 2) * D + ch; for (int c = 0; c < cbk; ++c) h = cp[(size_t)(c * 2) * D] * h + cp[(size_t)(c * 2 + 1) * D]; }
                    { const float* ap = AB + ((size_t)R + rowa) * D + ch; const float* bp = BB + ((size_t)R + rowa) * D + ch;
#pragma unroll 8
                      for (int s = 63; s >= 0; --s) { h = ap[(size_t)s * D] * h + bp[(size_t)s * D]; const size_t o = (size_t)(rowa + s) * D + ch; YO[o] = f2bf(bf2f(GG[o]) * (hf[s * 64 + lane] + h)); } }
                }
                SEAM(Lb + 4);
            }
        } else if (layer == 1) {
            if (IN(Lb + 0)) { PH_BEGIN(); ph_qkv(lds, tid, ws, 0, G, bid); SEAM(Lb + 0); }
            if (IN(Lb + 1)) { PH_BEGIN(); ph_attn_dif(lds, tid, ws, G, bid); SEAM(Lb + 1); }
            if (IN(Lb + 2)) { PH_BEGIN(); float* OD = (float*)(ws + X_OD); bf16_t* DO = (bf16_t*)(ws + X_DO);
                const float* dl = INP(I_DLAM); const float lam_init = 0.8f - 0.6f * 0.7408182206817179f;
                const float s1 = wave_sum(dl[lane] * dl[64 + lane]), s2 = wave_sum(dl[128 + lane] * dl[192 + lane]);
                const float lamf = expf(s1) - expf(s2) + lam_init;
                const f32x4 sub = *(const f32x4*)(INP(I_DSUB) + ((lane & 31) * 4)) * (1.f - lam_init);
                for (int row = gw; row < R; row += NGW) {
#pragma unroll
                    for (int j = 0; j < 8; ++j) { const size_t o = (size_t)row * D + j * 256 + lane * 4; const f32x4 v = *(const f32x4*)(OD + o) - *(const f32x4*)(OD + (size_t)R * D + o) * lamf;
                        float ss = (v[0] * v[0] + v[1] * v[1]) + (v[2] * v[2] + v[3] * v[3]);
#pragma unroll
                        for (int x = 1; x < 32; x <<= 1) ss += __shfl_xor(ss, x);
                        const float rs = 1.f / sqrtf(ss * (1.f / 128.f) + LN_EPS);
                        *(u32x2*)(DO + o) = pk4(v * rs * sub); }
                }
                SEAM(Lb + 2);
            }
        } else if (layer == 2) {
            if (IN(Lb + 0)) { PH_BEGIN(); ph_ret_qkvg(lds, tid, ws, G, bid); SEAM(Lb + 0); }
            if (IN(Lb + 1)) { PH_BEGIN(); ph_ret_s(lds, tid, ws, G, bid); SEAM(Lb + 1); }
            if (IN(Lb + 2)) { PH_BEGIN(); ph_ret_kv(lds, tid, ws, G, bid); SEAM(Lb + 2); }
            if (IN(Lb + 3)) { PH_BEGIN(); bf16_t* B3 = (bf16_t*)(ws + X_B3); float* KVT = (float*)(ws + X_KVT);
                for (size_t i = gtid; i < (size_t)64 * 32768; i += NGT) { const int e4 = (int)(i & 32767), hd = (int)(i >> 15) & 15, b = (int)(i >> 19);
                    const int h = hd >> 1, dir = hd & 1; const int dv = e4 >> 6, dk = (e4 & 63) * 4;
                    const float cdec = ex2(256.f * ret_log2g(dir ? 7 - h : h));
                    f32x4 acc = {0.f, 0.f, 0.f, 0.f};
#pragma unroll 1
                    for (int s = 0; s < 9; ++s) { const int pm = s == 0 ? 32 + b : (dir == 0 ? b * 8 + (s - 1) : b * 8 + (8 - s));
                        *(u32x2*)(B3 + (((size_t)pm * 8 + h) * 512 + dv) * 768 + dir * 256 + dk) = pk4(acc);
                        acc = acc * cdec + *(const f32x4*)(KVT + (((size_t)pm * 16 + hd) * 512 + dv) * 256 + dk); }
                }
                SEAM(Lb + 3);
            }
            if (IN(Lb + 4)) { PH_BEGIN(); ph_ret_out(lds, tid, ws, G, bid); SEAM(Lb + 4); }
            if (IN(Lb + 5)) { PH_BEGIN(); float* O2 = (float*)(ws + X_O2); bf16_t* RO = (bf16_t*)(ws + X_RO); bf16_t* SG = (bf16_t*)(ws + X_SG);
                for (int row = gw; row < R; row += NGW) {
#pragma unroll
                    for (int hh = 0; hh < 8; ++hh) { const size_t o = (size_t)row * 4096 + hh * 512 + lane * 4; const f32x4 v0 = *(const f32x4*)(O2 + o), v1 = *(const f32x4*)(O2 + o + 256);
                        const float ss = wave_sum((v0[0] * v0[0] + v0[1] * v0[1]) + (v0[2] * v0[2] + v0[3] * v0[3]) + (v1[0] * v1[0] + v1[1] * v1[1]) + (v1[2] * v1[2] + v1[3] * v1[3]));
                        const float rs = 1.f / sqrtf(ss * (1.f / 512.f) + LN_EPS);
                        const u32x2 g0 = *(const u32x2*)(SG + o), g1 = *(const u32x2*)(SG + o + 256);
                        f32x4 ga, gb2; ga[0] = __uint_as_float(g0.x << 16); ga[1] = __uint_as_float(g0.x & 0xffff0000u); ga[2] = __uint_as_float(g0.y << 16); ga[3] = __uint_as_float(g0.y & 0xffff0000u);
                        gb2[0] = __uint_as_float(g1.x << 16); gb2[1] = __uint_as_float(g1.x & 0xffff0000u); gb2[2] = __uint_as_float(g1.y << 16); gb2[3] = __uint_as_float(g1.y & 0xffff0000u);
                        *(u32x2*)(RO + o) = pk4(v0 * rs * ga); *(u32x2*)(RO + o + 256) = pk4(v1 * rs * gb2); }
                }
                SEAM(Lb + 5);
            }
        } else {
            if (IN(Lb + 0)) { PH_BEGIN(); ph_qkv(lds, tid, ws, 1, G, bid); SEAM(Lb + 0); }
            if (IN(Lb + 1)) { PH_BEGIN(); ph_attn_swa(lds, tid, ws, INP(I_SSINK), G, bid); SEAM(Lb + 1); }
        }

        if (IN(Lb + 7)) { PH_BEGIN(); LAYER_VARS(); if (layer == 2) ph_resid<4096>(lds, tid, ws, YIN, WOUT, nrows, modl + 2 * D, G, bid); else ph_resid<D>(lds, tid, ws, YIN, WOUT, nrows, modl + 2 * D, G, bid); SEAM(Lb + 7); }
#pragma unroll 1
        for (int which = 0; which < 2; ++which) {
            if (which == 1) {
                if (IN(Lb + 9)) { PH_BEGIN(); ph_up(lds, tid, ws, layer, nrows, G, bid); SEAM(Lb + 9); }
                if (IN(Lb + 10)) { PH_BEGIN(); LAYER_VARS(); ph_resid<FF>(lds, tid, ws, (const bf16_t*)(ws + X_ACT), (const bf16_t*)(ws + W_MLP2) + (size_t)layer * D * FF, nrows, modl + 5 * D, G, bid); SEAM(Lb + 10); }
            }
            const int pid = Lb + (which == 0 ? 8 : 11);
            if (IN(pid)) { PH_BEGIN(); LAYER_VARS();
                const float* lg = INP(I_LNG) + (size_t)(layer * 2 + which) * D; const float* lb = INP(I_LNB) + (size_t)(layer * 2 + which) * D;
                const bool fin = (layer == DEPTH - 1 && which == 1);
                const float* mbase = which == 0 ? modl + 3 * D : modl + 5 * MODW;
                for (int row = gw; row < nrows; row += NGW) {
                    const float* tp = Ts + (size_t)row * D + lane * 4;
                    f32x4 v[8]; float s = 0.f;
#pragma unroll
                    for (int j = 0; j < 8; ++j) { v[j] = *(const f32x4*)(tp + 256 * j); s += (v[j][0] + v[j][1]) + (v[j][2] + v[j][3]); }
                    const float mean = wave_sum(s) * (1.f / D); float s2 = 0.f;
#pragma unroll
                    for (int j = 0; j < 8; ++j) { v[j] = v[j] - mean; s2 += (v[j][0] * v[j][0] + v[j][1] * v[j][1]) + (v[j][2] * v[j][2] + v[j][3] * v[j][3]); }
                    const float rstd = 1.f / sqrtf(wave_sum(s2) * (1.f / D) + LN_EPS);
                    const float* mp = mbase + (size_t)mod_row(row) * MODW;
                    float* hp = (fin ? args.out : Hs) + (size_t)row * D + lane * 4;
#pragma unroll
                    for (int j = 0; j < 8; ++j) { const int c = lane * 4 + 256 * j; const f32x4 y = v[j] * rstd * *(const f32x4*)(lg + c) + *(const f32x4*)(lb + c);
                        *(f32x4*)(hp + 256 * j) = y;
                        if (!fin) { const f32x4 sh = *(const f32x4*)(mp + c), sc = *(const f32x4*)(mp + D + c); *(u32x2*)(Us + (size_t)row * D + c) = pk4(y * (sc + 1.f) + sh); } }
                }
                SEAM(pid);
            }
        }
    }
#undef IN
#undef SEAM
}

__global__ void marker_kernel(float* out, int n, float v) { const int i = blockIdx.x * blockDim.x + threadIdx.x; if (i < n) out[i] = v; }

static bool phase_used(int ph) {
    if (ph < 3) return true;
    const int layer = (ph - 3) / 12, k = (ph - 3) % 12;
    if (k >= 7) return true;
    const int nmix[4] = {5, 3, 6, 2};
    return k < nmix[layer];
}

extern "C" void kernel_launch(void* const* d_in, const int* in_sizes, int n_in, void* d_out, int out_size, void* d_ws, size_t ws_size, hipStream_t stream) {
    static int grid = 0;
    if (grid == 0) {
        int dev = 0, cus = 0;
        if (hipGetDevice(&dev) != hipSuccess || hipDeviceGetAttribute(&cus, hipDeviceAttributeMultiprocessorCount, dev) != hipSuccess) { grid = -1; }
        else if (hipFuncSetAttribute((const void*)fwd, hipFuncAttributeMaxDynamicSharedMemorySize, LDS_BYTES) != hipSuccess) { fprintf(stderr, "kernel_launch: hipFuncSetAttribute failed\n"); grid = -1; }
        else { int per_cu = 0; (void)hipOccupancyMaxActiveBlocksPerMultiprocessor(&per_cu, (const void*)fwd, NTHR, LDS_BYTES); (void)hipGetLastError(); grid = cus; }
    }
    if (grid < 0 || n_in != 26 || out_size != RL * D || ws_size < WS_END) {
        fprintf(stderr, "kernel_launch: bad configuration (grid %d n_in %d out %d ws %zu need %zu)\n", grid, n_in, out_size, ws_size, (size_t)WS_END);
        hipLaunchKernelGGL(marker_kernel, dim3((out_size + 255) / 256), dim3(256), 0, stream, (float*)d_out, out_size, ws_size < WS_END ? 1000.f : 3000.f);
        return;
    }
    (void)hipMemsetAsync((char*)d_ws + WS_CTL, 0, CTL_BYTES, stream);
    Args a{};
    for (int i = 0; i < 26; ++i) a.in[i] = (const float*)d_in[i];
    a.out = (float*)d_out; a.ws = (unsigned char*)d_ws;
#if MK_MULTI
    for (int ph = 0; ph < NPHASE; ++ph) { if (!phase_used(ph)) continue; a.ph_lo = ph; a.ph_hi = ph + 1; hipLaunchKernelGGL(fwd, dim3(grid), dim3(NTHR), LDS_BYTES, stream, a); }
#else
    a.ph_lo = 0; a.ph_hi = NPHASE;
    hipLaunchKernelGGL(fwd, dim3(grid), dim3(NTHR), LDS_BYTES, stream, a);
#endif
}
```

Before: 6.421 ms.

## Split-K the context-row tiles of residual GEMMs and fold reduction into LayerNorm

The residual-projection GEMMs now use a custom schedule: latent-row tiles run as full-K tiles, while the few context-row tiles are split eight ways along K and write fp32 partials to a new workspace region. The following LayerNorm phase sums those partials, applies alpha*h + gate*acc for context rows, and rebalances the row-to-wave assignment so context rows are spread across waves. The aim is to cut tail imbalance caused by the small context M-tiles. In exchange it adds extra partial-sum traffic, a per-unit K-tile count in the GEMM loop, and debug-only DUP_GROUP replay macros that do nothing by default.

```diff
diff --git a/kernel.hip b/kernel.hip
--- a/kernel.hip
+++ b/kernel.hip
@@ -41,6 +41,7 @@
 constexpr size_t X_Q2 = WS_X, X_K2 = WS_X + 36 * MiB, X_KTF = WS_X + 72 * MiB, X_KTB = WS_X + 108 * MiB, X_A3 = WS_X + 144 * MiB, X_B3 = WS_X + 252 * MiB,
                  X_KVT = WS_X + 468 * MiB, X_O2 = X_KVT, X_RO = WS_X, X_SG = WS_T;
 constexpr size_t X_Q3 = WS_X, X_K3 = WS_X + 36 * MiB, X_VT3 = WS_X + 48 * MiB, X_AO = WS_X + 60 * MiB;
+constexpr size_t X_PARTK = WS_X + 160 * MiB;
 constexpr size_t WS_END = WS_X + 756 * MiB;
 
 __device__ __forceinline__ unsigned cvt_pk_bf16(float lo, float hi) { unsigned r; asm volatile("v_cvt_pk_bf16_f32 %0, %1, %2" : "=v"(r) : "v"(lo), "v"(hi)); return r; }
@@ -69,23 +70,22 @@
 __host__ __device__ __forceinline__ int lds_byte(int r, int c) { const int st = (r >> 4) * 2 + (c >> 5), rr = r & 15, cc = c & 31, ob = rr * 64 + cc * 2; return st * 1024 + (ob ^ (((ob >> 9) & 1) << 5)); }
 __host__ __device__ __forceinline__ void stage_rc(int b, int& Rr, int& C) { const int st = b / 1024, sb = b % 1024, swz = sb ^ (((sb >> 9) & 1) << 5); Rr = (st >> 1) * 16 + swz / 64; C = (st & 1) * 32 + (swz % 64) / 2; }
 
-struct Unit { const char* a; const char* b; int pm, pn; };
+struct Unit { const char* a; const char* b; int pm, pn, nt, aux; };
 
 template <class Map> struct Order {
-    int nM, nN, nwg, G, c; Map map;
-    __device__ __forceinline__ void init(int nM_, int nN_, int G_, int c_, const Map& m) { nM = nM_; nN = nN_; nwg = nM_ * nN_; G = G_; c = c_; map = m; }
+    int nM, nN, nwg, G, c, nt; Map map;
+    __device__ __forceinline__ void init(int nM_, int nN_, int G_, int c_, int K_, const Map& m) { nM = nM_; nN = nN_; nwg = nM_ * nN_; G = G_; c = c_; nt = K_ / BK; map = m; }
     __device__ __forceinline__ bool next(int i, Unit& u) const {
         const long Lx = (long)i * G + c; if (Lx >= nwg) return false;
         int wgid = (int)Lx; { const int q = nwg / NXCD, r = nwg % NXCD, xcd = wgid % NXCD, off = wgid / NXCD; wgid = (xcd < r ? xcd * (q + 1) : r * (q + 1) + (xcd - r) * q) + off; }
         const int nig = WGM * nN, gid = wgid / nig, fm = gid * WGM, gsz = (nM - fm) < WGM ? (nM - fm) : WGM;
-        u.pm = fm + ((wgid % nig) % gsz); u.pn = (wgid % nig) / gsz; map(u); return true;
+        u.pm = fm + ((wgid % nig) % gsz); u.pn = (wgid % nig) / gsz; u.nt = nt; u.aux = 0; map(u); return true;
     }
 };
 
 template <class Epi, class Sched, bool ALIGN_EPI>
 __device__ __forceinline__ void gemm_phase(LAS unsigned char* lds, const int tid, const int K, const int lda, const int ldb, const Sched& S, const Epi& E) {
     const int wid = __builtin_amdgcn_readfirstlane(tid >> 6), lane = tid & 63, wr = wid >> 2, wc = wid & 3, fr = lane & 15, fq = lane >> 4;
-    const int nt = K / BK;
     unsigned voffA[2], voffB[2];
 #pragma unroll
     for (int i = 0; i < 2; ++i) { int Rr, C; stage_rc(tid * 16 + i * 8192, Rr, C); voffA[i] = (unsigned)(Rr * lda + C) * 2u; voffB[i] = (unsigned)(Rr * ldb + C) * 2u; }
@@ -126,7 +126,7 @@
 #pragma unroll 1
     for (;;) {
         const bool has_next = S.next(ui + 1, nxt);
-        const char* nA = has_next ? nxt.a : cA; const char* nB = has_next ? nxt.b : cB;
+        const char* nA = has_next ? nxt.a : cA; const char* nB = has_next ? nxt.b : cB; const int nt = cur.nt;
 #pragma unroll 1
         for (int t = 0; t < nt; t += 2) {
             const bool last = (t == nt - 2);
@@ -190,13 +190,32 @@
     __device__ __forceinline__ void operator()(Unit& u) const { const int half = u.pn & 1, h = u.pn >> 1; const size_t ph = (size_t)u.pm * 8 + h;
         u.a = A3 + ((size_t)u.pm * 256 * 8 + h) * 768 * 2; u.b = B3 + (ph * 512 + half * 256) * 768 * 2; } };
 
+struct OrderResid {
+    const char* A; const char* W; int K, nfullM, nsplitM, G, c;
+    __device__ __forceinline__ bool next(int i, Unit& u) const {
+        const int L = i * G + c, nfull = nfullM * 8;
+        if (L < nfull) { int wgid = L; { const int q = nfull / 8, xcd = wgid % 8, off = wgid / 8; wgid = xcd * q + off; }
+            const int nig = 8 * 8, gid = wgid / nig, fm = gid * 8; u.pm = fm + ((wgid % nig) % 8); u.pn = (wgid % nig) / 8; u.nt = K / 64; u.aux = 0;
+            u.a = A + (size_t)u.pm * 256 * K * 2; u.b = W + (size_t)u.pn * 256 * K * 2; return true; }
+        const int s = L - nfull; if (s >= nsplitM * 64) return false;
+        const int xcd = s & 7, j = s >> 3, combo = (xcd * nsplitM * 8) / 8 + (j >> 3), pn = j & 7, cp = combo >> 3, ks = combo & 7;
+        u.pm = nfullM + cp; u.pn = pn; u.nt = K / 512; u.aux = 1 + ks;
+        u.a = A + ((size_t)u.pm * 256 * K + ks * (K / 8)) * 2; u.b = W + ((size_t)pn * 256 * K + ks * (K / 8)) * 2; return true;
+    }
+};
 struct EpiResid {
-    const float* H; float* T; const float* gate;
+    const float* H; float* T; const float* gate; float* PARTK;
     __device__ __forceinline__ void operator()(const Acc& acc, const Unit& u, int wr, int wc, int fr, int fq) const {
-        EPI_ROWS(ai, m) { const int row = u.pm * 256 + ai * 128 + wr * 64 + m * 16 + fr; const float* gp = gate + (size_t)mod_row(row) * MODW;
-            EPI_COLS(bj, n) { const int col = u.pn * 256 + bj * 128 + wc * 32 + n * 16 + fq * 4; const size_t o = (size_t)row * D + col;
-                const f32x4 h = *(const f32x4*)(H + o), g = *(const f32x4*)(gp + col); *(f32x4*)(T + o) = h * ALPHA + g * acc[ai][bj][m][n]; }
-            asm volatile("" ::: "memory"); }
+        if (u.aux == 0) {
+            EPI_ROWS(ai, m) { const int row = u.pm * 256 + ai * 128 + wr * 64 + m * 16 + fr; const float* gp = gate + (size_t)mod_row(row) * MODW;
+                EPI_COLS(bj, n) { const int col = u.pn * 256 + bj * 128 + wc * 32 + n * 16 + fq * 4; const size_t o = (size_t)row * D + col;
+                    const f32x4 h = *(const f32x4*)(H + o), g = *(const f32x4*)(gp + col); *(f32x4*)(T + o) = h * ALPHA + g * acc[ai][bj][m][n]; }
+                asm volatile("" ::: "memory"); }
+        } else {
+            float* pb = PARTK + (size_t)(u.aux - 1) * RC * D;
+            EPI_ROWS(ai, m) { const int row = u.pm * 256 + ai * 128 + wr * 64 + m * 16 + fr - RL;
+                EPI_COLS(bj, n) { const int col = u.pn * 256 + bj * 128 + wc * 32 + n * 16 + fq * 4; *(f32x4*)(pb + (size_t)row * D + col) = acc[ai][bj][m][n]; } }
+        }
     }
 };
 struct EpiMlpUp {
@@ -507,47 +526,47 @@
 __device__ __forceinline__ const float* input_ptr(const Args& a, int k) { asm volatile("" : "+v"(k)); k = __builtin_amdgcn_readfirstlane(k); return a.in[k]; }
 #define PHFN __device__ __forceinline__
 PHFN void ph_lru_in(LAS unsigned char* lds, const int tid, unsigned char* ws, int G, int bid) {
-    pg8::Order<MapPlain> S; S.init(R / 256, 16, G, bid, MapPlain{(const char*)(ws + WS_U), (const char*)(ws + W_LRU_IN), (size_t)256 * D * 2, (size_t)256 * D * 2});
+    pg8::Order<MapPlain> S; S.init(R / 256, 16, G, bid, D, MapPlain{(const char*)(ws + WS_U), (const char*)(ws + W_LRU_IN), (size_t)256 * D * 2, (size_t)256 * D * 2});
     EpiLruIn E{(bf16_t*)(ws + X_GG), (float*)(ws + X_REC)};
     pg8::gemm_phase<EpiLruIn, pg8::Order<MapPlain>, true>(lds, tid, D, D, D, S, E);
 }
 PHFN void ph_lru_gate(LAS unsigned char* lds, const int tid, unsigned char* ws, const float* gb, int G, int bid) {
-    pg8::Order<MapLruGate> S; S.init(R / 256, 32, G, bid, MapLruGate{(const char*)(ws + X_XCB), (const char*)(ws + W_LRU_G)});
+    pg8::Order<MapLruGate> S; S.init(R / 256, 32, G, bid, 256, MapLruGate{(const char*)(ws + X_XCB), (const char*)(ws + W_LRU_G)});
     EpiLruGate E{(const float*)(ws + X_XCF), gb, (const float*)(ws + WS_SP), (float*)(ws + X_AB), (float*)(ws + X_BB)};
     pg8::gemm_phase<EpiLruGate, pg8::Order<MapLruGate>, true>(lds, tid, 256, D, 256, S, E);
 }
 PHFN void ph_qkv(LAS unsigned char* lds, const int tid, unsigned char* ws, int swa, int G, int bid) {
-    pg8::Order<MapPlain> S; S.init(R / 256, swa ? 12 : 24, G, bid, MapPlain{(const char*)(ws + WS_U), (const char*)(ws + (swa ? W_SWA_QKV : W_DIF_QKV)), (size_t)256 * D * 2, (size_t)256 * D * 2});
+    pg8::Order<MapPlain> S; S.init(R / 256, swa ? 12 : 24, G, bid, D, MapPlain{(const char*)(ws + WS_U), (const char*)(ws + (swa ? W_SWA_QKV : W_DIF_QKV)), (size_t)256 * D * 2, (size_t)256 * D * 2});
     EpiQKV E{(bf16_t*)(ws + X_Q1), (bf16_t*)(ws + X_K1), (bf16_t*)(ws + (swa ? X_VT3 : X_VT1)), swa ? 512 : 2048, swa ? 6 : 7, swa ? 8 : 16};
     pg8::gemm_phase<EpiQKV, pg8::Order<MapPlain>, true>(lds, tid, D, D, D, S, E);
 }
 PHFN void ph_ret_qkvg(LAS unsigned char* lds, const int tid, unsigned char* ws, int G, int bid) {
-    pg8::Order<MapPlain> S; S.init(R / 256, 48, G, bid, MapPlain{(const char*)(ws + WS_U), (const char*)(ws + W_RET_QKVG), (size_t)256 * D * 2, (size_t)256 * D * 2});
+    pg8::Order<MapPlain> S; S.init(R / 256, 48, G, bid, D, MapPlain{(const char*)(ws + WS_U), (const char*)(ws + W_RET_QKVG), (size_t)256 * D * 2, (size_t)256 * D * 2});
     EpiRetQKVG E{(bf16_t*)(ws + X_Q2), (bf16_t*)(ws + X_K2), (bf16_t*)(ws + X_KTF), (bf16_t*)(ws + X_KTB), (bf16_t*)(ws + X_A3), (bf16_t*)(ws + X_B3), (bf16_t*)(ws + X_SG)};
     pg8::gemm_phase<EpiRetQKVG, pg8::Order<MapPlain>, true>(lds, tid, D, D, D, S, E);
 }
 PHFN void ph_ret_s(LAS unsigned char* lds, const int tid, unsigned char* ws, int G, int bid) {
-    pg8::Order<MapRetS> S; S.init(R / 256, 8, G, bid, MapRetS{(const char*)(ws + X_Q2), (const char*)(ws + X_K2)});
+    pg8::Order<MapRetS> S; S.init(R / 256, 8, G, bid, 256, MapRetS{(const char*)(ws + X_Q2), (const char*)(ws + X_K2)});
     EpiRetS E{(bf16_t*)(ws + X_A3)};
     pg8::gemm_phase<EpiRetS, pg8::Order<MapRetS>, true>(lds, tid, 256, D, D, S, E);
 }
 PHFN void ph_ret_kv(LAS unsigned char* lds, const int tid, unsigned char* ws, int G, int bid) {
-    pg8::Order<MapRetKV> S; S.init(R / 256, 32, G, bid, MapRetKV{(const char*)(ws + X_B3), (const char*)(ws + X_KTF), (const char*)(ws + X_KTB)});
+    pg8::Order<MapRetKV> S; S.init(R / 256, 32, G, bid, 256, MapRetKV{(const char*)(ws + X_B3), (const char*)(ws + X_KTF), (const char*)(ws + X_KTB)});
     EpiRetKV E{(float*)(ws + X_KVT)};
     pg8::gemm_phase<EpiRetKV, pg8::Order<MapRetKV>, true>(lds, tid, 256, 768, 256, S, E);
 }
 PHFN void ph_ret_out(LAS unsigned char* lds, const int tid, unsigned char* ws, int G, int bid) {
-    pg8::Order<MapRetOut> S; S.init(R / 256, 16, G, bid, MapRetOut{(const char*)(ws + X_A3), (const char*)(ws + X_B3)});
+    pg8::Order<MapRetOut> S; S.init(R / 256, 16, G, bid, 768, MapRetOut{(const char*)(ws + X_A3), (const char*)(ws + X_B3)});
     EpiRetOut E{(float*)(ws + X_O2)};
     pg8::gemm_phase<EpiRetOut, pg8::Order<MapRetOut>, true>(lds, tid, 768, 8 * 768, 768, S, E);
 }
 template <int K> PHFN void ph_resid(LAS unsigned char* lds, const int tid, unsigned char* ws, const bf16_t* A, const bf16_t* W, int nrows, const float* gate, int G, int bid) {
-    pg8::Order<MapPlain> S; S.init(nrows / 256, 8, G, bid, MapPlain{(const char*)A, (const char*)W, (size_t)256 * K * 2, (size_t)256 * K * 2});
-    EpiResid E{(const float*)(ws + WS_H), (float*)(ws + WS_T), gate};
-    pg8::gemm_phase<EpiResid, pg8::Order<MapPlain>, true>(lds, tid, K, K, K, S, E);
+    OrderResid S{(const char*)A, (const char*)W, K, RL / 256, (nrows - RL) / 256, G, bid};
+    EpiResid E{(const float*)(ws + WS_H), (float*)(ws + WS_T), gate, (float*)(ws + X_PARTK)};
+    pg8::gemm_phase<EpiResid, OrderResid, true>(lds, tid, K, K, K, S, E);
 }
 PHFN void ph_up(LAS unsigned char* lds, const int tid, unsigned char* ws, int layer, int nrows, int G, int bid) {
-    pg8::Order<MapPlain> S; S.init(nrows / 256, FF / 256, G, bid, MapPlain{(const char*)(ws + WS_U), (const char*)(ws + W_MLP1) + (size_t)layer * D * FF * 2, (size_t)256 * D * 2, (size_t)256 * D * 2});
+    pg8::Order<MapPlain> S; S.init(nrows / 256, FF / 256, G, bid, D, MapPlain{(const char*)(ws + WS_U), (const char*)(ws + W_MLP1) + (size_t)layer * D * FF * 2, (size_t)256 * D * 2, (size_t)256 * D * 2});
     EpiMlpUp E{(bf16_t*)(ws + X_ACT)};
     pg8::gemm_phase<EpiMlpUp, pg8::Order<MapPlain>, true>(lds, tid, D, D, D, S, E);
 }
@@ -576,6 +595,23 @@
     }
 }
 
+
+__device__ __forceinline__ int phase_group(int ph) {
+    if (ph < 1) return 0; if (ph < 3) return 1;
+    const int layer = (ph - 3) / 12, k = (ph - 3) % 12;
+    if (k == 7) return 14; if (k == 8 || k == 11) return 15; if (k == 9) return 16; if (k == 10) return 17;
+    if (layer == 0) return k == 0 ? 2 : (k == 2 ? 4 : 3);
+    if (layer == 1) return 5 + k;
+    if (layer == 2) return k == 0 ? 8 : (k <= 2 ? 9 : (k == 4 ? 11 : 10));
+    return 12 + k;
+}
+#ifdef DUP_GROUP
+#define REPLOOP(k) _Pragma("unroll 1") for (int rep_ = 0, nrep_ = (phase_group(k) == DUP_GROUP ? 2 : 1); rep_ < nrep_; ++rep_)
+#define NBAR (DUP_GROUP == 18 ? 2 : 1)
+#else
+#define REPLOOP(k)
+#define NBAR 1
+#endif
 __global__ void __launch_bounds__(NTHR, 2) fwd(Args args) {
     extern __shared__ __attribute__((aligned(16))) unsigned char lds_raw[];
     LAS unsigned char* lds = (LAS unsigned char*)lds_raw;
@@ -598,9 +634,9 @@
     (void)MOD; (void)SP; (void)PART; (void)Hs; (void)Ts; (void)Us;
 #define INP(k) input_ptr(args, (k))
 #define SEAM(k) do { if ((k) + 1 < hi) { unsigned char* wsb = launder_ptr(args.ws); XcdBarrier bar; bar.bar = (unsigned*)(wsb + WS_CTL) + CW_BAR; bar.x = xb_xcc_id(); \
-    bar.st = (volatile LAS unsigned*)(lds + MISC_OFF) + 8; xcd_barrier(bar); } } while (0)
-
-    if (IN(0)) { PH_BEGIN();
+    bar.st = (volatile LAS unsigned*)(lds + MISC_OFF) + 8; for (int nb_ = 0; nb_ < NBAR; ++nb_) xcd_barrier(bar); } } while (0)
+
+    if (IN(0)) { REPLOOP(0) { PH_BEGIN();
         LAS float* sl = (LAS float*)(lds + 81920);
         for (int i = tid; i < 5 * D; i += NTHR) { const int r = i >> 11, k = i & (D - 1); const float v = r < 4 ? INP(I_C)[r * D + k] : INP(I_CCTX)[k]; sl[i] = siluf(v); }
         __syncthreads();
@@ -639,9 +675,9 @@
             tr_job(INP(I_W2) + (size_t)l * D * FF, FF, D, (bf16_t*)(ws + W_MLP2) + (size_t)l * D * FF, scr, lane, gw, NGW, base);
         }
         __syncthreads();
-        SEAM(0);
-    }
-    if (IN(1)) { PH_BEGIN();
+        } SEAM(0);
+    }
+    if (IN(1)) { REPLOOP(1) { PH_BEGIN();
         for (size_t i = gtid; i < (size_t)4 * 5 * MODW; i += NGT) { const int n = (int)(i % MODW); const int l = (int)(i / (5 * MODW));
             float s = INP(I_ADAB)[l * MODW + n];
 #pragma unroll
@@ -650,14 +686,14 @@
         for (size_t i = gtid; i < 2 * D; i += NGT) { const float lam = INP(I_LLAM)[i]; const float x = ex2(-lam * LOG2E);
             const float sp = x < 0.05f ? x * (1.f + x * (-0.5f + x * (1.f / 3.f + x * (-0.25f + x * (0.2f - x * (1.f / 6.f)))))) : logf(1.f + x);
             SP[i] = -8.f * sp; }
-        SEAM(1);
-    }
-    if (IN(2)) { PH_BEGIN();
+        } SEAM(1);
+    }
+    if (IN(2)) { REPLOOP(2) { PH_BEGIN();
         for (size_t i = gtid; i < (size_t)R * (D / 4); i += NGT) { const int row = (int)(i >> 9), c4 = (int)(i & 511) * 4;
             const f32x4 v = row < RL ? *(const f32x4*)(INP(I_X) + (size_t)row * D + c4) : *(const f32x4*)(INP(I_CTX) + (size_t)(row - RL) * D + c4);
             const float* mp = MOD + (size_t)mod_row(row) * MODW; const f32x4 sh = *(const f32x4*)(mp + c4), sc = *(const f32x4*)(mp + D + c4);
             *(f32x4*)(Hs + (size_t)row * D + c4) = v; *(u32x2*)(Us + (size_t)row * D + c4) = pk4(v * (sc + 1.f) + sh); }
-        SEAM(2);
+        } SEAM(2);
     }
 
 #pragma unroll 1
@@ -672,8 +708,8 @@
 #define LRU_VARS() bf16_t* GG = (bf16_t*)(ws + X_GG); float* REC = (float*)(ws + X_REC); bf16_t* XCB = (bf16_t*)(ws + X_XCB); float* XCF = (float*)(ws + X_XCF); \
             float* AB = (float*)(ws + X_AB); float* BB = (float*)(ws + X_BB); float* CAR = (float*)(ws + X_CARRY); bf16_t* YO = (bf16_t*)(ws + X_YIN); \
             (void)GG; (void)REC; (void)XCB; (void)XCF; (void)AB; (void)BB; (void)CAR; (void)YO;
-            if (IN(Lb + 0)) { PH_BEGIN(); ph_lru_in(lds, tid, ws, G, bid); SEAM(Lb + 0); }
-            if (IN(Lb + 1)) { PH_BEGIN(); LRU_VARS();
+            if (IN(Lb + 0)) { REPLOOP(Lb + 0) { PH_BEGIN(); ph_lru_in(lds, tid, ws, G, bid); } SEAM(Lb + 0); }
+            if (IN(Lb + 1)) { REPLOOP(Lb + 1) { PH_BEGIN(); LRU_VARS();
                 const float* cw = INP(I_LCW); const float* cb = INP(I_LCB);
                 for (size_t i = gtid; i < (size_t)R * (D / 4); i += NGT) { const int row = (int)(i >> 9), c4 = (int)(i & 511) * 4;
                     const int t = row < RL ? (row & (SEQ - 1)) : ((row - RL) & (CTX - 1)), len = row < RL ? SEQ : CTX;
@@ -681,10 +717,10 @@
 #pragma unroll
                     for (int k = 0; k < 4; ++k) { const int tt = t + k - 2; if (tt >= 0 && tt < len) a += *(const f32x4*)(cw + k * D + c4) * *(const f32x4*)(REC + (size_t)(row + k - 2) * D + c4); }
                     *(f32x4*)(XCF + (size_t)row * D + c4) = a; *(u32x2*)(XCB + (size_t)row * D + c4) = pk4(a); }
-                SEAM(Lb + 1);
+                } SEAM(Lb + 1);
             }
-            if (IN(Lb + 2)) { PH_BEGIN(); ph_lru_gate(lds, tid, ws, INP(I_LGB), G, bid); SEAM(Lb + 2); }
-            if (IN(Lb + 3)) { PH_BEGIN(); LRU_VARS();
+            if (IN(Lb + 2)) { REPLOOP(Lb + 2) { PH_BEGIN(); ph_lru_gate(lds, tid, ws, INP(I_LGB), G, bid); } SEAM(Lb + 2); }
+            if (IN(Lb + 3)) { REPLOOP(Lb + 3) { PH_BEGIN(); LRU_VARS();
                 for (int task = gw; task < 2 * 4 * 36 * 32; task += NGW) {
                     const int g = task & 31, c = (task >> 5) % 36, b = ((task >> 5) / 36) & 3, dir = (task >> 5) / 144; const int ch = g * 64 + lane;
                     int row0, stp;
@@ -696,9 +732,9 @@
                     for (int s = 0; s < 64; ++s) { const float a = ap[s * st], bb = bp[s * st]; pa *= a; h = a * h + bb; }
                     float* cp = CAR + (((size_t)(dir * 4 + b) * 36 + c) * 2) * D + ch; cp[0] = pa; cp[D] = h;
                 }
-                SEAM(Lb + 3);
+                } SEAM(Lb + 3);
             }
-            if (IN(Lb + 4)) { PH_BEGIN(); LRU_VARS();
+            if (IN(Lb + 4)) { REPLOOP(Lb + 4) { PH_BEGIN(); LRU_VARS();
                 LAS float* hf = (LAS float*)(lds + wave * 16384);
                 for (int task = gw; task < 4 * 36 * 32; task += NGW) {
                     const int g = task & 31, n = (task >> 5) % 36, b = (task >> 5) / 36; const int ch = g * 64 + lane;
@@ -715,12 +751,12 @@
 #pragma unroll 8
                       for (int s = 63; s >= 0; --s) { h = ap[(size_t)s * D] * h + bp[(size_t)s * D]; const size_t o = (size_t)(rowa + s) * D + ch; YO[o] = f2bf(bf2f(GG[o]) * (hf[s * 64 + lane] + h)); } }
                 }
-                SEAM(Lb + 4);
+                } SEAM(Lb + 4);
             }
         } else if (layer == 1) {
-            if (IN(Lb + 0)) { PH_BEGIN(); ph_qkv(lds, tid, ws, 0, G, bid); SEAM(Lb + 0); }
-            if (IN(Lb + 1)) { PH_BEGIN(); ph_attn_dif(lds, tid, ws, G, bid); SEAM(Lb + 1); }
-            if (IN(Lb + 2)) { PH_BEGIN(); float* OD = (float*)(ws + X_OD); bf16_t* DO = (bf16_t*)(ws + X_DO);
+            if (IN(Lb + 0)) { REPLOOP(Lb + 0) { PH_BEGIN(); ph_qkv(lds, tid, ws, 0, G, bid); } SEAM(Lb + 0); }
+            if (IN(Lb + 1)) { REPLOOP(Lb + 1) { PH_BEGIN(); ph_attn_dif(lds, tid, ws, G, bid); } SEAM(Lb + 1); }
+            if (IN(Lb + 2)) { REPLOOP(Lb + 2) { PH_BEGIN(); float* OD = (float*)(ws + X_OD); bf16_t* DO = (bf16_t*)(ws + X_DO);
                 const float* dl = INP(I_DLAM); const float lam_init = 0.8f - 0.6f * 0.7408182206817179f;
                 const float s1 = wave_sum(dl[lane] * dl[64 + lane]), s2 = wave_sum(dl[128 + lane] * dl[192 + lane]);
                 const float lamf = expf(s1) - expf(s2) + lam_init;
@@ -734,13 +770,13 @@
                         const float rs = 1.f / sqrtf(ss * (1.f / 128.f) + LN_EPS);
                         *(u32x2*)(DO + o) = pk4(v * rs * sub); }
                 }
-                SEAM(Lb + 2);
+                } SEAM(Lb + 2);
             }
         } else if (layer == 2) {
-            if (IN(Lb + 0)) { PH_BEGIN(); ph_ret_qkvg(lds, tid, ws, G, bid); SEAM(Lb + 0); }
-            if (IN(Lb + 1)) { PH_BEGIN(); ph_ret_s(lds, tid, ws, G, bid); SEAM(Lb + 1); }
-            if (IN(Lb + 2)) { PH_BEGIN(); ph_ret_kv(lds, tid, ws, G, bid); SEAM(Lb + 2); }
-            if (IN(Lb + 3)) { PH_BEGIN(); bf16_t* B3 = (bf16_t*)(ws + X_B3); float* KVT = (float*)(ws + X_KVT);
+            if (IN(Lb + 0)) { REPLOOP(Lb + 0) { PH_BEGIN(); ph_ret_qkvg(lds, tid, ws, G, bid); } SEAM(Lb + 0); }
+            if (IN(Lb + 1)) { REPLOOP(Lb + 1) { PH_BEGIN(); ph_ret_s(lds, tid, ws, G, bid); } SEAM(Lb + 1); }
+            if (IN(Lb + 2)) { REPLOOP(Lb + 2) { PH_BEGIN(); ph_ret_kv(lds, tid, ws, G, bid); } SEAM(Lb + 2); }
+            if (IN(Lb + 3)) { REPLOOP(Lb + 3) { PH_BEGIN(); bf16_t* B3 = (bf16_t*)(ws + X_B3); float* KVT = (float*)(ws + X_KVT);
                 for (size_t i = gtid; i < (size_t)64 * 32768; i += NGT) { const int e4 = (int)(i & 32767), hd = (int)(i >> 15) & 15, b = (int)(i >> 19);
                     const int h = hd >> 1, dir = hd & 1; const int dv = e4 >> 6, dk = (e4 & 63) * 4;
                     const float cdec = ex2(256.f * ret_log2g(dir ? 7 - h : h));
@@ -750,10 +786,10 @@
                         *(u32x2*)(B3 + (((size_t)pm * 8 + h) * 512 + dv) * 768 + dir * 256 + dk) = pk4(acc);
                         acc = acc * cdec + *(const f32x4*)(KVT + (((size_t)pm * 16 + hd) * 512 + dv) * 256 + dk); }
                 }
-                SEAM(Lb + 3);
+                } SEAM(Lb + 3);
             }
-            if (IN(Lb + 4)) { PH_BEGIN(); ph_ret_out(lds, tid, ws, G, bid); SEAM(Lb + 4); }
-            if (IN(Lb + 5)) { PH_BEGIN(); float* O2 = (float*)(ws + X_O2); bf16_t* RO = (bf16_t*)(ws + X_RO); bf16_t* SG = (bf16_t*)(ws + X_SG);
+            if (IN(Lb + 4)) { REPLOOP(Lb + 4) { PH_BEGIN(); ph_ret_out(lds, tid, ws, G, bid); } SEAM(Lb + 4); }
+            if (IN(Lb + 5)) { REPLOOP(Lb + 5) { PH_BEGIN(); float* O2 = (float*)(ws + X_O2); bf16_t* RO = (bf16_t*)(ws + X_RO); bf16_t* SG = (bf16_t*)(ws + X_SG);
                 for (int row = gw; row < R; row += NGW) {
 #pragma unroll
                     for (int hh = 0; hh < 8; ++hh) { const size_t o = (size_t)row * 4096 + hh * 512 + lane * 4; const f32x4 v0 = *(const f32x4*)(O2 + o), v1 = *(const f32x4*)(O2 + o + 256);
@@ -764,30 +800,46 @@
                         gb2[0] = __uint_as_float(g1.x << 16); gb2[1] = __uint_as_float(g1.x & 0xffff0000u); gb2[2] = __uint_as_float(g1.y << 16); gb2[3] = __uint_as_float(g1.y & 0xffff0000u);
                         *(u32x2*)(RO + o) = pk4(v0 * rs * ga); *(u32x2*)(RO + o + 256) = pk4(v1 * rs * gb2); }
                 }
-                SEAM(Lb + 5);
+                } SEAM(Lb + 5);
             }
         } else {
-            if (IN(Lb + 0)) { PH_BEGIN(); ph_qkv(lds, tid, ws, 1, G, bid); SEAM(Lb + 0); }
-            if (IN(Lb + 1)) { PH_BEGIN(); ph_attn_swa(lds, tid, ws, INP(I_SSINK), G, bid); SEAM(Lb + 1); }
-        }
-
-        if (IN(Lb + 7)) { PH_BEGIN(); LAYER_VARS(); if (layer == 2) ph_resid<4096>(lds, tid, ws, YIN, WOUT, nrows, modl + 2 * D, G, bid); else ph_resid<D>(lds, tid, ws, YIN, WOUT, nrows, modl + 2 * D, G, bid); SEAM(Lb + 7); }
+            if (IN(Lb + 0)) { REPLOOP(Lb + 0) { PH_BEGIN(); ph_qkv(lds, tid, ws, 1, G, bid); } SEAM(Lb + 0); }
+            if (IN(Lb + 1)) { REPLOOP(Lb + 1) { PH_BEGIN(); ph_attn_swa(lds, tid, ws, INP(I_SSINK), G, bid); } SEAM(Lb + 1); }
+        }
+
+        if (IN(Lb + 7)) { REPLOOP(Lb + 7) { PH_BEGIN(); LAYER_VARS(); if (layer == 2) ph_resid<4096>(lds, tid, ws, YIN, WOUT, nrows, modl + 2 * D, G, bid); else ph_resid<D>(lds, tid, ws, YIN, WOUT, nrows, modl + 2 * D, G, bid); } SEAM(Lb + 7); }
 #pragma unroll 1
         for (int which = 0; which < 2; ++which) {
             if (which == 1) {
-                if (IN(Lb + 9)) { PH_BEGIN(); ph_up(lds, tid, ws, layer, nrows, G, bid); SEAM(Lb + 9); }
-                if (IN(Lb + 10)) { PH_BEGIN(); LAYER_VARS(); ph_resid<FF>(lds, tid, ws, (const bf16_t*)(ws + X_ACT), (const bf16_t*)(ws + W_MLP2) + (size_t)layer * D * FF, nrows, modl + 5 * D, G, bid); SEAM(Lb + 10); }
+                if (IN(Lb + 9)) { REPLOOP(Lb + 9) { PH_BEGIN(); ph_up(lds, tid, ws, layer, nrows, G, bid); } SEAM(Lb + 9); }
+                if (IN(Lb + 10)) { REPLOOP(Lb + 10) { PH_BEGIN(); LAYER_VARS(); ph_resid<FF>(lds, tid, ws, (const bf16_t*)(ws + X_ACT), (const bf16_t*)(ws + W_MLP2) + (size_t)layer * D * FF, nrows, modl + 5 * D, G, bid); } SEAM(Lb + 10); }
             }
             const int pid = Lb + (which == 0 ? 8 : 11);
-            if (IN(pid)) { PH_BEGIN(); LAYER_VARS();
+            if (IN(pid)) { REPLOOP(pid) { PH_BEGIN(); LAYER_VARS();
                 const float* lg = INP(I_LNG) + (size_t)(layer * 2 + which) * D; const float* lb = INP(I_LNB) + (size_t)(layer * 2 + which) * D;
                 const bool fin = (layer == DEPTH - 1 && which == 1);
                 const float* mbase = which == 0 ? modl + 3 * D : modl + 5 * MODW;
-                for (int row = gw; row < nrows; row += NGW) {
+                for (int t = gw; t < 2048; t += NGW) {
+                  int r0, nr, rc = -1;
+                  if (nrows == RL) { r0 = 4 * t; nr = 4; } else if (t < 1024) { rc = RL + t; r0 = 3 * t; nr = 3; } else { r0 = 3072 + (t - 1024) * 5; nr = 5; }
+#pragma unroll 1
+                  for (int q = (rc >= 0 ? -1 : 0); q < nr; ++q) { const int row = q < 0 ? rc : r0 + q;
                     const float* tp = Ts + (size_t)row * D + lane * 4;
                     f32x4 v[8]; float s = 0.f;
-#pragma unroll
-                    for (int j = 0; j < 8; ++j) { v[j] = *(const f32x4*)(tp + 256 * j); s += (v[j][0] + v[j][1]) + (v[j][2] + v[j][3]); }
+if (row < RL) {
+#pragma unroll
+                        for (int j = 0; j < 8; ++j) v[j] = *(const f32x4*)(tp + 256 * j);
+                    } else {
+                        const float* hp0 = Hs + (size_t)row * D + lane * 4; const float* gp = modl + 4 * MODW + (which == 0 ? 2 : 5) * D + lane * 4;
+                        const float* pk = (const float*)(ws + X_PARTK) + (size_t)(row - RL) * D + lane * 4;
+#pragma unroll
+                        for (int j = 0; j < 8; ++j) { f32x4 a = *(const f32x4*)(pk + 256 * j);
+#pragma unroll
+                            for (int ks = 1; ks < 8; ++ks) a += *(const f32x4*)(pk + (size_t)ks * RC * D + 256 * j);
+                            v[j] = *(const f32x4*)(hp0 + 256 * j) * ALPHA + *(const f32x4*)(gp + 256 * j) * a; }
+                    }
+#pragma unroll
+                    for (int j = 0; j < 8; ++j) s += (v[j][0] + v[j][1]) + (v[j][2] + v[j][3]);
                     const float mean = wave_sum(s) * (1.f / D); float s2 = 0.f;
 #pragma unroll
                     for (int j = 0; j < 8; ++j) { v[j] = v[j] - mean; s2 += (v[j][0] * v[j][0] + v[j][1] * v[j][1]) + (v[j][2] * v[j][2] + v[j][3] * v[j][3]); }
@@ -798,8 +850,9 @@
                     for (int j = 0; j < 8; ++j) { const int c = lane * 4 + 256 * j; const f32x4 y = v[j] * rstd * *(const f32x4*)(lg + c) + *(const f32x4*)(lb + c);
                         *(f32x4*)(hp + 256 * j) = y;
                         if (!fin) { const f32x4 sh = *(const f32x4*)(mp + c), sc = *(const f32x4*)(mp + D + c); *(u32x2*)(Us + (size_t)row * D + c) = pk4(y * (sc + 1.f) + sh); } }
+                  }
                 }
-                SEAM(pid);
+                } SEAM(pid);
             }
         }
     }
```

Result: faster. 6.007 ms (-6.4%).
